# Performance work log

Measured on AMD Instinct MI355X. Metric: run time of the kernel, lower is better.

The kernel has to match this reference:

```python
"""Hybrid streaming-encoder residual block (DEPTH post-norm layers).

Each layer: one combined input projection of the residual stream x whose columns
are partitioned between two parallel head groups (Hymba style):
  group A: HGRN2 gated linear recurrence with state expansion (4 heads, 128x128 state)
  group B: mLSTM matrix memory (4 heads, qk dim 64, v dim 128), stabilised chunkwise form
Head-group outputs are normalised, gated, concatenated and mapped by one output
projection; DeepNorm post-LN residual x <- LN(alpha*x + mixer(x)); then a SwiGLU FFN
with the same DeepNorm post-LN; then a gated per-layer input embedding is added.

Inputs:  x (BATCH, SEQ, D_MODEL) float32, p (DEPTH, BATCH, SEQ, 256) float32, weights.
Output:  (BATCH, SEQ, D_MODEL).
"""
import jax, jax.numpy as jnp
from jax import lax

D_MODEL = 1024
BATCH = 4
SEQ = 8192
DEPTH = 1

CHUNK = 64
PLE_DIM = 256
HG_HEADS = 4
HG_DK = 128
HG_DV = (D_MODEL // 2) // HG_HEADS
HG_WIDTH = HG_HEADS * HG_DV
ML_HEADS = 4
ML_DV = (D_MODEL // 2) // ML_HEADS
ML_DQK = ML_DV // 2
ML_WIDTH = ML_HEADS * ML_DV
MIX_WIDTH = HG_WIDTH + ML_WIDTH
CONV_K = 4
D_FF = ((8 * D_MODEL + 3 * 256 - 1) // (3 * 256)) * 256
ALPHA = float((2 * DEPTH) ** 0.25)
BETA = float((8 * DEPTH) ** -0.25)
LN_EPS = 1e-5
RMS_EPS = 1e-6
ML_I_BIAS = -2.0
ML_F_BIAS_LO = 3.0
ML_F_BIAS_HI = 6.0
PROJ_SIZES = (
    HG_HEADS * HG_DK,
    HG_HEADS * HG_DK,
    HG_WIDTH,
    HG_WIDTH,
    ML_HEADS * ML_DQK,
    ML_HEADS * ML_DQK,
    ML_WIDTH,
    ML_WIDTH,
    ML_HEADS,
    ML_HEADS,
)
PROJ_WIDTH = sum(PROJ_SIZES)


def _split_cols(u):
    idx, acc = [], 0
    for s in PROJ_SIZES[:-1]:
        acc += s
        idx.append(acc)
    return jnp.split(u, idx, axis=-1)


def layer_norm(x, g, b):
    xf = x.astype(jnp.float32)
    mu = jnp.mean(xf, -1, keepdims=True)
    var = jnp.mean(jnp.square(xf - mu), -1, keepdims=True)
    return ((xf - mu) * lax.rsqrt(var + LN_EPS)).astype(x.dtype) * g + b


def head_rms_norm(h, g):
    hf = h.astype(jnp.float32)
    hf = hf * lax.rsqrt(jnp.mean(hf * hf, -1, keepdims=True) + RMS_EPS)
    B, S, H, Dh = h.shape
    return hf.reshape(B, S, H * Dh).astype(g.dtype) * g


def causal_conv(x, w, b):
    S = x.shape[1]
    xp = jnp.pad(x, ((0, 0), (CONV_K - 1, 0), (0, 0)))
    out = xp[:, 0:S] * w[0]
    for k in range(1, CONV_K):
        out = out + xp[:, k:k + S] * w[k]
    return out + b


def to_chunks(t):
    B, S, H, D = t.shape
    return t.reshape(B, S // CHUNK, CHUNK, H, D).transpose(1, 0, 3, 2, 4)


def gate_chunks(t):
    B, S, H = t.shape
    return t.reshape(B, S // CHUNK, CHUNK, H).transpose(1, 0, 3, 2)


def from_chunks(t):
    N, B, H, C, D = t.shape
    return t.transpose(1, 0, 3, 2, 4).reshape(B, N * C, H, D)


def hgrn2_mixer(q, log_f, k, v):
    """HGRN2: S_t = diag(f_t) S_{t-1} + k_t outer v_t (k_t = 1 - f_t); o_t = S_t^T q_t.
    q, log_f, k: [B,S,H,DK]; v: [B,S,H,DV] -> [B,S,H,DV]. Chunkwise, exact."""
    B, S, H, DK = q.shape
    DV = v.shape[-1]
    mask = jnp.tril(jnp.ones((CHUNK, CHUNK), dtype=bool))[:, :, None]

    def step(state, inp):
        q_, g_, k_, v_ = inp
        b = jnp.cumsum(g_, axis=2)
        diff = b[:, :, :, None, :] - b[:, :, None, :, :]
        decay = jnp.exp(jnp.where(mask, diff, -jnp.inf))
        scores = jnp.einsum('bhtd,bhsd,bhtsd->bhts', q_, k_, decay)
        o_intra = jnp.einsum('bhts,bhsv->bhtv', scores, v_)
        o_inter = jnp.einsum('bhtd,bhdv->bhtv', q_ * jnp.exp(b), state)
        b_last = b[:, :, -1:, :]
        k_dec = k_ * jnp.exp(b_last - b)
        new_state = jnp.exp(b_last[:, :, 0, :])[..., None] * state + jnp.einsum('bhsd,bhsv->bhdv', k_dec, v_)
        return new_state, o_intra + o_inter

    state0 = jnp.zeros((B, H, DK, DV), jnp.float32)
    _, o = lax.scan(step, state0, (to_chunks(q), to_chunks(log_f), to_chunks(k), to_chunks(v)))
    return from_chunks(o).astype(v.dtype)


def mlstm_mixer(q, k, v, i_pre, log_f):
    """mLSTM: C_t = f_t C_{t-1} + i_t k_t v_t^T, n_t = f_t n_{t-1} + i_t k_t,
    h_t = (q_t^T C_t) / max(|n_t . q_t|, 1), i_t = exp(i_pre), f_t = sigmoid.
    Stabilised with running max m (state kept scaled by exp(-m)); chunkwise-parallel.
    q,k: [B,S,H,DQK]; v: [B,S,H,DV]; i_pre, log_f: [B,S,H] -> [B,S,H,DV]."""
    B, S, H, DQK = q.shape
    DV = v.shape[-1]
    q = q * (DQK ** -0.5)
    mask = jnp.tril(jnp.ones((CHUNK, CHUNK), dtype=bool))

    def step(carry, inp):
        C_st, n_st, m_st = carry
        q_, k_, v_, ig, lf = inp
        g = jnp.cumsum(lf, axis=-1)
        dmat = g[..., :, None] - g[..., None, :] + ig[..., None, :]
        dmat = jnp.where(mask, dmat, -jnp.inf)
        m_inter = g + m_st[..., None]
        m_t = jnp.maximum(m_inter, jnp.max(dmat, -1))
        w_intra = jnp.exp(dmat - m_t[..., None])
        w_inter = jnp.exp(m_inter - m_t)
        qk = jnp.einsum('bhtd,bhsd->bhts', q_, k_) * w_intra
        num = jnp.einsum('bhts,bhsv->bhtv', qk, v_) + w_inter[..., None] * jnp.einsum('bhtd,bhdv->bhtv', q_, C_st)
        den = jnp.sum(qk, -1) + w_inter * jnp.einsum('bhtd,bhd->bht', q_, n_st)
        h = num / jnp.maximum(jnp.abs(den), jnp.exp(-m_t))[..., None]
        g_last = g[..., -1]
        a = g_last[..., None] - g + ig
        m_new = jnp.maximum(g_last + m_st, jnp.max(a, -1))
        ws = jnp.exp(a - m_new[..., None])
        w_old = jnp.exp(g_last + m_st - m_new)
        C_new = w_old[..., None, None] * C_st + jnp.einsum('bhs,bhsd,bhsv->bhdv', ws, k_, v_)
        n_new = w_old[..., None] * n_st + jnp.einsum('bhs,bhsd->bhd', ws, k_)
        return (C_new, n_new, m_new), h

    carry0 = (jnp.zeros((B, H, DQK, DV), jnp.float32),
              jnp.zeros((B, H, DQK), jnp.float32),
              jnp.zeros((B, H), jnp.float32))
    _, h = lax.scan(step, carry0, (to_chunks(q), to_chunks(k), to_chunks(v),
                                   gate_chunks(i_pre), gate_chunks(log_f)))
    return from_chunks(h).astype(v.dtype)


def setup_inputs(seed: int = 0) -> dict:
    key = jax.random.key(seed)
    ks = jax.random.split(key, 20)
    f32 = jnp.float32
    nrm = lambda k, shape, scale: jax.random.normal(k, shape, f32) * scale
    x = nrm(ks[0], (BATCH, SEQ, D_MODEL), 1.0)
    p = nrm(ks[1], (DEPTH, BATCH, SEQ, PLE_DIM), 1.0)
    w_in = nrm(ks[2], (DEPTH, D_MODEL, PROJ_WIDTH), D_MODEL ** -0.5)
    b_in = nrm(ks[3], (DEPTH, PROJ_WIDTH), 0.02)
    ig_off = PROJ_WIDTH - 2 * ML_HEADS
    fg_off = PROJ_WIDTH - ML_HEADS
    b_in = b_in.at[:, ig_off:fg_off].add(ML_I_BIAS)
    b_in = b_in.at[:, fg_off:].add(jnp.linspace(ML_F_BIAS_LO, ML_F_BIAS_HI, ML_HEADS, dtype=f32))
    hg_lb_logits = nrm(ks[4], (DEPTH + 1, HG_HEADS * HG_DK), 0.5)
    ml_conv_w = nrm(ks[5], (DEPTH, CONV_K, 2 * ML_HEADS * ML_DQK), CONV_K ** -0.5)
    ml_conv_b = nrm(ks[6], (DEPTH, 2 * ML_HEADS * ML_DQK), 0.02)
    hg_norm_g = 1.0 + nrm(ks[7], (DEPTH, HG_WIDTH), 0.02)
    ml_norm_g = 1.0 + nrm(ks[8], (DEPTH, ML_WIDTH), 0.02)
    w_out = nrm(ks[9], (DEPTH, MIX_WIDTH, D_MODEL), BETA * MIX_WIDTH ** -0.5)
    ln1_g = 1.0 + nrm(ks[10], (DEPTH, D_MODEL), 0.02)
    ln1_b = nrm(ks[11], (DEPTH, D_MODEL), 0.02)
    w_ffn_gate = nrm(ks[12], (DEPTH, D_MODEL, D_FF), D_MODEL ** -0.5)
    w_ffn_up = nrm(ks[13], (DEPTH, D_MODEL, D_FF), D_MODEL ** -0.5)
    w_ffn_down = nrm(ks[14], (DEPTH, D_FF, D_MODEL), BETA * D_FF ** -0.5)
    ln2_g = 1.0 + nrm(ks[15], (DEPTH, D_MODEL), 0.02)
    ln2_b = nrm(ks[16], (DEPTH, D_MODEL), 0.02)
    ple_w_proj = nrm(ks[17], (DEPTH, PLE_DIM, D_MODEL), PLE_DIM ** -0.5)
    ple_w_gate = nrm(ks[18], (DEPTH, D_MODEL, D_MODEL), D_MODEL ** -0.5)
    ple_b_gate = nrm(ks[19], (DEPTH, D_MODEL), 0.02)
    return {"x": x, "p": p, "w_in": w_in, "b_in": b_in, "hg_lb_logits": hg_lb_logits,
            "ml_conv_w": ml_conv_w, "ml_conv_b": ml_conv_b, "hg_norm_g": hg_norm_g,
            "ml_norm_g": ml_norm_g, "w_out": w_out, "ln1_g": ln1_g, "ln1_b": ln1_b,
            "w_ffn_gate": w_ffn_gate, "w_ffn_up": w_ffn_up, "w_ffn_down": w_ffn_down,
            "ln2_g": ln2_g, "ln2_b": ln2_b, "ple_w_proj": ple_w_proj,
            "ple_w_gate": ple_w_gate, "ple_b_gate": ple_b_gate}


def reference(x, p, w_in, b_in, hg_lb_logits, ml_conv_w, ml_conv_b, hg_norm_g, ml_norm_g,
              w_out, ln1_g, ln1_b, w_ffn_gate, w_ffn_up, w_ffn_down, ln2_g, ln2_b,
              ple_w_proj, ple_w_gate, ple_b_gate):
    B, S, _ = x.shape
    lower_bounds = jnp.cumsum(jax.nn.softmax(hg_lb_logits.astype(jnp.float32), axis=0), axis=0)
    for i in range(DEPTH):
        u = x @ w_in[i] + b_in[i]
        hq, hf, hv, hgate, mq, mk, mv, mo, mig, mfg = _split_cols(u)

        lb = lower_bounds[i]
        log_f = jnp.logaddexp(jnp.log(lb), jnp.log1p(-lb) + jax.nn.log_sigmoid(hf.astype(jnp.float32)))
        k_hg = -jnp.expm1(log_f)
        o_hg = hgrn2_mixer(jax.nn.silu(hq).reshape(B, S, HG_HEADS, HG_DK),
                           log_f.reshape(B, S, HG_HEADS, HG_DK),
                           k_hg.reshape(B, S, HG_HEADS, HG_DK),
                           hv.reshape(B, S, HG_HEADS, HG_DV))
        o_hg = head_rms_norm(o_hg, hg_norm_g[i]) * jax.nn.silu(hgate)

        qk_c = jax.nn.silu(causal_conv(jnp.concatenate([mq, mk], -1), ml_conv_w[i], ml_conv_b[i]))
        mq_c, mk_c = jnp.split(qk_c, 2, axis=-1)
        h_ml = mlstm_mixer(mq_c.reshape(B, S, ML_HEADS, ML_DQK),
                           mk_c.reshape(B, S, ML_HEADS, ML_DQK),
                           mv.reshape(B, S, ML_HEADS, ML_DV),
                           mig.astype(jnp.float32),
                           jax.nn.log_sigmoid(mfg.astype(jnp.float32)))
        o_ml = head_rms_norm(h_ml, ml_norm_g[i]) * jax.nn.sigmoid(mo)

        mix = jnp.concatenate([o_hg, o_ml], -1) @ w_out[i]
        x = layer_norm(ALPHA * x + mix, ln1_g[i], ln1_b[i])

        ffn = (jax.nn.silu(x @ w_ffn_gate[i]) * (x @ w_ffn_up[i])) @ w_ffn_down[i]
        x = layer_norm(ALPHA * x + ffn, ln2_g[i], ln2_b[i])

        x = x + jax.nn.sigmoid(x @ ple_w_gate[i] + ple_b_gate[i]) * (p[i] @ ple_w_proj[i])
    return x
```

## Files before the change

kernel.hip:

```cpp
#include <hip/hip_runtime.h>
#include <cstdio>
#include <cstdint>


#ifndef MK_N_LAUNCHES
#define MK_N_LAUNCHES 1
#endif

namespace pg8 {
#define PG8_LAS __attribute__((address_space(3)))
typedef unsigned short bf16_t;
typedef short bf16x8 __attribute__((ext_vector_type(8)));
typedef float f32x4 __attribute__((ext_vector_type(4)));
typedef float f32x2 __attribute__((ext_vector_type(2)));
typedef unsigned u32x4 __attribute__((ext_vector_type(4)));
typedef unsigned u32x2 __attribute__((ext_vector_type(2)));
constexpr int BM = 256, BK = 64, HALF = 128, HTB = HALF * BK * 2, STAGE_BYTES = 8 * HTB, NXCD = 8, WGM = 8;

__host__ __device__ __forceinline__ int lds_byte(int r, int c) { const int st = (r >> 4) * 2 + (c >> 5), rr = r & 15, cc = c & 31, ob = rr * 64 + cc * 2; return st * 1024 + (ob ^ (((ob >> 9) & 1) << 5)); }
__host__ __device__ __forceinline__ void stage_rc(int b, int& R, int& C) { const int st = b / 1024, sb = b % 1024, swz = sb ^ (((sb >> 9) & 1) << 5); R = (st >> 1) * 16 + swz / 64; C = (st & 1) * 32 + (swz % 64) / 2; }
__host__ __device__ __forceinline__ int perm32(int rho) { const int n = rho >> 4, i = rho & 15; return 8 * (i >> 2) + 4 * n + (i & 3); }

struct Unit { int pm, pn; };
struct Gemm { const bf16_t* A; const bf16_t* Bt; int M, N, K; };

struct StaticOrder {
    int nM, nN, nwg, G, c;
    __host__ __device__ void init(int M, int N, int G_, int c_) { nM = M / BM; nN = N / BM; nwg = nM * nN; G = G_; c = c_; }
    __host__ __device__ bool next(int i, Unit& u) const {
        const long L = (long)i * G + c; if (L >= nwg) return false;
        int wgid = (int)L; { const int q = nwg / NXCD, r = nwg % NXCD, xcd = wgid % NXCD, off = wgid / NXCD; wgid = (xcd < r ? xcd * (q + 1) : r * (q + 1) + (xcd - r) * q) + off; }
        const int nig = WGM * nN, gid = wgid / nig, fm = gid * WGM, gsz = (nM - fm) < WGM ? (nM - fm) : WGM;
        u.pm = fm + ((wgid % nig) % gsz); u.pn = (wgid % nig) / gsz; return true;
    }
    __device__ __forceinline__ void a_ready(const Unit&) const {}
    __device__ __forceinline__ void done(const Unit&) const {}
};

typedef __bf16 bf16v2_t __attribute__((ext_vector_type(2)));
__device__ __forceinline__ unsigned cvt_pk_bf16(float lo, float hi) { const f32x2 v = {lo, hi}; return __builtin_bit_cast(unsigned, __builtin_convertvector(v, bf16v2_t)); }

template <class Epi, class Sched, bool ALIGN_EPI = false, bool SP2 = false>
__device__ __forceinline__ void gemm_phase(PG8_LAS unsigned char* lds, const Gemm g, const Sched& S, const Epi& E) {
    const int tid = threadIdx.x, wid = __builtin_amdgcn_readfirstlane(tid >> 6), lane = tid & 63, wr = wid >> 2, wc = wid & 3, fr = lane & 15, fq = lane >> 4;
    const int K = g.K, nt = K / BK;
    unsigned voffA[2], voffB[2];
#pragma unroll
    for (int i = 0; i < 2; ++i) { int R, C; stage_rc(tid * 16 + i * 8192, R, C); const int Rb = Epi::PERM ? ((R & ~31) + perm32(R & 31)) : R;
        voffA[i] = (unsigned)(R * K + C) * 2u; voffB[i] = (unsigned)(Rb * K + C) * 2u; }
    const size_t kstep = (size_t)(BK * 2);
    const size_t hstep = (size_t)HALF * K * 2;
    const size_t tstep = 2 * hstep;
    const unsigned ldsw = (unsigned)wid * 1024u;
    const int aoff = lds_byte(wr * 64 + fr, fq * 8), boff = lds_byte(wc * 32 + fr, fq * 8);
#define PG8_SA(b, h) (((b) * 2 + (h)) * HTB)
#define PG8_SB(b, h) ((4 + (b) * 2 + (h)) * HTB)
#define PG8_STAGE(bufoff, gbase, voff) do { _Pragma("unroll") for (int _i = 0; _i < 2; ++_i) \
        __builtin_amdgcn_global_load_lds((const unsigned*)((const char*)(gbase) + (voff)[_i]), (PG8_LAS unsigned*)(lds + (bufoff) + ldsw + _i * 8192), 16, 0, 0); } while (0)
#define PG8_LDA(dst, b, h) do { _Pragma("unroll") for (int m = 0; m < 4; ++m) _Pragma("unroll") for (int k = 0; k < 2; ++k) dst[m][k] = *(const PG8_LAS bf16x8*)(lds + PG8_SA(b, h) + aoff + m * 2048 + k * 1024); } while (0)
#define PG8_LDB(dst, b, h) do { _Pragma("unroll") for (int n = 0; n < 2; ++n) _Pragma("unroll") for (int k = 0; k < 2; ++k) dst[n][k] = *(const PG8_LAS bf16x8*)(lds + PG8_SB(b, h) + boff + n * 2048 + k * 1024); } while (0)
#define PG8_MMA(ai, bj, At, Bt) do { __builtin_amdgcn_s_setprio(1); _Pragma("unroll") for (int m = 0; m < 4; ++m) _Pragma("unroll") for (int n = 0; n < 2; ++n) _Pragma("unroll") for (int k = 0; k < 2; ++k) \
        acc[ai][bj][m][n] = __builtin_amdgcn_mfma_f32_16x16x32_bf16(Bt[n][k], At[m][k], acc[ai][bj][m][n], 0, 0, 0); __builtin_amdgcn_s_setprio(0); } while (0)
#define PG8_WAIT_V(n) asm volatile("s_waitcnt vmcnt(" #n ")" ::: "memory")
#define PG8_WAIT_L(n) asm volatile("s_waitcnt lgkmcnt(" #n ")" ::: "memory")
#define PG8_BAR __builtin_amdgcn_s_barrier()
#define PG8_SCHED __builtin_amdgcn_sched_barrier(0)
    Unit cur, nxt; int ui = 0;
    if (!S.next(0, cur)) return;
    f32x4 acc[2][2][4][2];
#pragma unroll
    for (int a = 0; a < 2; ++a)
#pragma unroll
        for (int b = 0; b < 2; ++b)
#pragma unroll
            for (int m = 0; m < 4; ++m)
#pragma unroll
                for (int n = 0; n < 2; ++n) acc[a][b][m][n] = (f32x4){0.f, 0.f, 0.f, 0.f};
    bf16x8 At[4][2], B0[2][2], B1[2][2];
    const char* cA = (const char*)g.A + (size_t)cur.pm * tstep; const char* cB = (const char*)g.Bt + (size_t)cur.pn * tstep;
    S.a_ready(cur);
    if constexpr (SP2) {
        PG8_STAGE(PG8_SB(0, 0), cB, voffB); PG8_STAGE(PG8_SB(0, 1), cB + hstep, voffB); PG8_STAGE(PG8_SA(0, 0), cA, voffA); PG8_STAGE(PG8_SA(0, 1), cA + hstep, voffA);
        if (wr == 1) PG8_BAR;
        PG8_WAIT_V(2); PG8_BAR;
        PG8_STAGE(PG8_SB(1, 0), cB + kstep, voffB); PG8_STAGE(PG8_SA(1, 0), cA + kstep, voffA); PG8_STAGE(PG8_SB(1, 1), cB + hstep + kstep, voffB);
        PG8_WAIT_V(6); PG8_BAR;
    } else {
        PG8_STAGE(PG8_SB(0, 0), cB, voffB); PG8_STAGE(PG8_SA(0, 0), cA, voffA); PG8_STAGE(PG8_SB(0, 1), cB + hstep, voffB); PG8_STAGE(PG8_SA(0, 1), cA + hstep, voffA);
        if (wr == 1) PG8_BAR;
        PG8_WAIT_V(4); PG8_BAR;
        PG8_STAGE(PG8_SB(1, 0), cB + kstep, voffB); PG8_STAGE(PG8_SA(1, 0), cA + kstep, voffA); PG8_STAGE(PG8_SB(1, 1), cB + hstep + kstep, voffB);
        PG8_WAIT_V(6); PG8_BAR;
    }
    for (;;) {
        const bool has_next = S.next(ui + 1, nxt);
        const char* nA = has_next ? (const char*)g.A + (size_t)nxt.pm * tstep : cA; const char* nB = has_next ? (const char*)g.Bt + (size_t)nxt.pn * tstep : cB;
        for (int t = 0; t < nt; t += 2) {
            const bool last = (t == nt - 2);
            const char* a1 = cA + (size_t)(t + 1) * kstep;
            const char* a2 = last ? nA : cA + (size_t)(t + 2) * kstep; const char* b2 = last ? nB : cB + (size_t)(t + 2) * kstep;
            const char* a3 = a2 + kstep; const char* b3 = b2 + kstep;
            if (last && has_next) S.a_ready(nxt);
            if constexpr (SP2) {
            PG8_LDB(B0, 0, 0); PG8_LDB(B1, 0, 1); PG8_SCHED; PG8_LDA(At, 0, 0); PG8_STAGE(PG8_SA(1, 1), a1 + hstep, voffA);
            PG8_WAIT_V(8); PG8_WAIT_L(0); PG8_BAR; PG8_MMA(0, 0, At, B0); PG8_MMA(0, 1, At, B1); PG8_BAR; PG8_SCHED;
            PG8_LDA(At, 0, 1); PG8_STAGE(PG8_SB(0, 0), b2, voffB); PG8_STAGE(PG8_SB(0, 1), b2 + hstep, voffB); PG8_STAGE(PG8_SA(0, 0), a2, voffA);
            PG8_WAIT_V(8); PG8_WAIT_L(0); PG8_BAR; PG8_MMA(1, 0, At, B0); PG8_MMA(1, 1, At, B1); PG8_BAR; PG8_SCHED;
            PG8_LDB(B0, 1, 0); PG8_LDB(B1, 1, 1); PG8_SCHED; PG8_LDA(At, 1, 0); PG8_STAGE(PG8_SA(0, 1), a2 + hstep, voffA);
            PG8_WAIT_V(8); PG8_WAIT_L(0); PG8_BAR; PG8_MMA(0, 0, At, B0); PG8_MMA(0, 1, At, B1); PG8_BAR; PG8_SCHED;
            PG8_LDA(At, 1, 1); PG8_STAGE(PG8_SB(1, 0), b3, voffB); PG8_STAGE(PG8_SB(1, 1), b3 + hstep, voffB); PG8_STAGE(PG8_SA(1, 0), a3, voffA);
            PG8_WAIT_V(8); PG8_WAIT_L(0); PG8_BAR; PG8_MMA(1, 0, At, B0); PG8_MMA(1, 1, At, B1); PG8_BAR; PG8_SCHED;
            } else {
            PG8_LDB(B0, 0, 0); PG8_SCHED; PG8_LDA(At, 0, 0); PG8_STAGE(PG8_SA(1, 1), a1 + hstep, voffA);
            PG8_WAIT_L(8); PG8_BAR; PG8_WAIT_L(0); PG8_MMA(0, 0, At, B0); PG8_BAR; PG8_SCHED;
            PG8_LDB(B1, 0, 1); PG8_STAGE(PG8_SB(0, 0), b2, voffB);
            PG8_BAR; PG8_WAIT_L(0); PG8_MMA(0, 1, At, B1); PG8_BAR;
            PG8_LDA(At, 0, 1); PG8_STAGE(PG8_SA(0, 0), a2, voffA);
            PG8_BAR; PG8_WAIT_L(0); PG8_MMA(1, 0, At, B0); PG8_BAR; PG8_SCHED;
            PG8_STAGE(PG8_SB(0, 1), b2 + hstep, voffB);
            PG8_WAIT_V(6); PG8_BAR; PG8_MMA(1, 1, At, B1); PG8_BAR;
            PG8_LDB(B0, 1, 0); PG8_SCHED; PG8_LDA(At, 1, 0); PG8_STAGE(PG8_SA(0, 1), a2 + hstep, voffA);
            PG8_WAIT_L(8); PG8_BAR; PG8_WAIT_L(0); PG8_MMA(0, 0, At, B0); PG8_BAR; PG8_SCHED;
            PG8_LDB(B1, 1, 1); PG8_STAGE(PG8_SB(1, 0), b3, voffB);
            PG8_BAR; PG8_WAIT_L(0); PG8_MMA(0, 1, At, B1); PG8_BAR;
            PG8_LDA(At, 1, 1); PG8_STAGE(PG8_SA(1, 0), a3, voffA);
            PG8_BAR; PG8_WAIT_L(0); PG8_MMA(1, 0, At, B0); PG8_BAR; PG8_SCHED;
            PG8_STAGE(PG8_SB(1, 1), b3 + hstep, voffB);
            PG8_WAIT_V(6); PG8_BAR; PG8_MMA(1, 1, At, B1); PG8_BAR;
            }
        }
        if constexpr (ALIGN_EPI) { if (wr == 0) PG8_BAR; }
        E(acc, cur, wr, wc, fr, fq); S.done(cur);
        if (!has_next) break;
#pragma unroll
        for (int a = 0; a < 2; ++a)
#pragma unroll
            for (int b = 0; b < 2; ++b)
#pragma unroll
                for (int m = 0; m < 4; ++m)
#pragma unroll
                    for (int n = 0; n < 2; ++n) acc[a][b][m][n] = (f32x4){0.f, 0.f, 0.f, 0.f};
        cur = nxt; cA = nA; cB = nB; ++ui;
        if constexpr (ALIGN_EPI) { if (wr == 1) PG8_BAR; }
    }
    PG8_WAIT_V(0);
    if constexpr (!ALIGN_EPI) { if (wr == 0) PG8_BAR; }
    PG8_BAR;
#undef PG8_SA
#undef PG8_SB
#undef PG8_STAGE
#undef PG8_LDA
#undef PG8_LDB
#undef PG8_MMA
#undef PG8_WAIT_V
#undef PG8_WAIT_L
#undef PG8_BAR
#undef PG8_SCHED
}
}

#ifndef PG8_SP2
#define PG8_SP2 true
#endif
#ifndef PG8_ALIGN
#define PG8_ALIGN true
#endif

constexpr int NWAVES = 8;
constexpr int NPHASE = 9;
constexpr int N_LAUNCHES = MK_N_LAUNCHES;
constexpr int BATCH = 4, SEQ = 8192, D = 1024, M = BATCH * SEQ, PLE = 256, FF = 2816;
constexpr int PROJW = 3592, NIN = 3584;
constexpr int NGU = 2 * FF;
constexpr size_t MiB0 = 1u << 20;
constexpr float ALPHA = 1.189207115002721f;
constexpr float LN_EPS = 1e-5f, RMS_EPS = 1e-6f;
constexpr size_t UO_Q = 0, UO_K = 32 * MiB0, UO_V = 64 * MiB0, UO_G = 96 * MiB0, UO_MQ = 128 * MiB0, UO_MK = 144 * MiB0, UO_MV = 160 * MiB0, UO_MO = 192 * MiB0;
constexpr int C_HQ = 0, C_HF = 512, C_HV = 1024, C_HG = 1536, C_MQ = 2048, C_MK = 2304, C_MV = 2560, C_MO = 3072;

constexpr size_t MiB = 1u << 20;
constexpr size_t WS_CTL = 0, CTL_ZERO_BYTES = 1 * MiB;
constexpr int CW_BAR = 4096;
constexpr size_t CTL_CS_GU = 64 * 1024, CTL_BW_GU = CTL_CS_GU + NGU * 4, CTL_CS_PG = CTL_BW_GU + NGU * 4, CTL_BW_PG = CTL_CS_PG + D * 4;
static_assert(CTL_BW_PG + D * 4 <= 128 * 1024, "ctl vectors");
constexpr size_t CTL_ST1 = 256 * 1024, CTL_ST2 = 512 * 1024;
static_assert(CTL_ST2 + (size_t)M * 8 <= CTL_ZERO_BYTES, "ctl stats");
constexpr size_t WS_OML = 1 * MiB;
constexpr size_t WS_WIN = 2 * MiB;
constexpr size_t WS_WOUT = 9 * MiB;
constexpr size_t WS_WGU = 11 * MiB;
constexpr size_t WS_WDN = 22 * MiB;
constexpr size_t WS_WPG = 28 * MiB;
constexpr size_t WS_WPP = 30 * MiB;
constexpr size_t WS_GATES = 31 * MiB;
constexpr size_t WS_XB = 32 * MiB;
constexpr size_t WS_PB = 96 * MiB;
constexpr size_t WS_U = 112 * MiB;
constexpr size_t WS_LOGF = 336 * MiB;
constexpr size_t WS_ER = 400 * MiB;
constexpr size_t WS_EL = 401 * MiB;
constexpr size_t WS_ASC = 402 * MiB;
constexpr size_t WS_MLS = 403 * MiB;
constexpr size_t WS_MLN = 404 * MiB;
constexpr size_t WS_HGS = 408 * MiB;
constexpr size_t WS_MLC = 440 * MiB;
constexpr size_t WS_HGI = 456 * MiB;
constexpr size_t WS_MLCI = 488 * MiB;
constexpr size_t WS_MLNI = 504 * MiB;
constexpr size_t WS_MLI = 505 * MiB;
constexpr size_t WS_END = 506 * MiB;

constexpr int RING_OFF = 0, RING_BYTES = 131072;
constexpr int LDS_BYTES = 163840;
constexpr int LDSCTL_OFF = LDS_BYTES - 1024, MISC_OFF = LDSCTL_OFF + 320;

#define GAS __attribute__((address_space(1)))
#define LAS __attribute__((address_space(3)))
typedef unsigned short bf16;
typedef unsigned v4u __attribute__((ext_vector_type(4)));
typedef unsigned v2u __attribute__((ext_vector_type(2)));
typedef float f32x4 __attribute__((ext_vector_type(4)));
typedef float f32x2 __attribute__((ext_vector_type(2)));
typedef GAS unsigned gu32;
#define RLX_AGENT __ATOMIC_RELAXED, __HIP_MEMORY_SCOPE_AGENT
#define LDS_WAIT() asm volatile("s_waitcnt lgkmcnt(0)" ::: "memory")
#define VM_WAIT() asm volatile("s_waitcnt vmcnt(0)" ::: "memory")
__device__ __forceinline__ unsigned f2bf(float f) { unsigned u = __builtin_bit_cast(unsigned, f); return (u + 0x7fffu + ((u >> 16) & 1u)) >> 16; }
__device__ __forceinline__ unsigned pk2(float lo, float hi) { return f2bf(lo) | (f2bf(hi) << 16); }
__device__ __forceinline__ float bf2f(unsigned short b) { return __builtin_bit_cast(float, (unsigned)b << 16); }
__device__ __forceinline__ float bflo(unsigned w) { return __builtin_bit_cast(float, w << 16); }
__device__ __forceinline__ float bfhi(unsigned w) { return __builtin_bit_cast(float, w & 0xffff0000u); }
__device__ __forceinline__ float fsigmoid(float x) { return __builtin_amdgcn_rcpf(1.0f + __expf(-x)); }
__device__ __forceinline__ float fsilu(float x) { return x * fsigmoid(x); }
__device__ __forceinline__ float wave_sum(float v) {
#pragma unroll
    for (int o = 1; o < 64; o <<= 1) v += __shfl_xor(v, o);
    return v;
}

#define XB_TMO      128
#define XB_XCNT(j)  (256  + 64 * (j))
#define XB_XSUB(j)  (1280 + 64 * (j))
#define XB_XGEN(j)  (2304 + 64 * (j))
#define XB_TOP      3328
#define XB_TOPGEN   3392
#define XCD_BAR_WORDS 3456
#define XB_SPIN_CAP (1u << 22)
__device__ __forceinline__ unsigned xb_ld(unsigned* p)              { return __hip_atomic_load(p, __ATOMIC_RELAXED, __HIP_MEMORY_SCOPE_AGENT); }
__device__ __forceinline__ unsigned xb_add(unsigned* p, unsigned v) { return __hip_atomic_fetch_add(p, v, __ATOMIC_RELAXED, __HIP_MEMORY_SCOPE_AGENT); }
__device__ __forceinline__ unsigned xb_xcc_id() { return (unsigned)__builtin_amdgcn_s_getreg((3 << 11) | 20) & 0xFu; }
#define XB_SPIN(cond, bar) do { unsigned _sp = 0; while (cond) { __builtin_amdgcn_s_sleep(1); \
    if ((++_sp & 255u) == 0u) { if (xb_ld(&(bar)[XB_TMO])) break; if (_sp > XB_SPIN_CAP) { atomicAdd(&(bar)[XB_TMO], 1u); break; } } } } while (0)
struct XcdBarrier { unsigned* bar; unsigned x; volatile LAS unsigned* st; };
__device__ __forceinline__ XcdBarrier xcd_barrier_post(unsigned* bar, volatile LAS unsigned* st) {
    XcdBarrier b; b.bar = bar; b.x = xb_xcc_id(); b.st = st;
    if (threadIdx.x == 0) (void)xb_add(&bar[XB_XCNT(b.x)], 1u);
    return b;
}
__device__ __forceinline__ void xcd_barrier_complete(unsigned* bar, unsigned x, unsigned& nloc, unsigned& nx) {
    const unsigned G = gridDim.x * gridDim.y * gridDim.z;
    unsigned sum, cnt, mine, sp = 0u;
    for (;;) {
        sum = 0u; cnt = 0u; mine = 0u;
#pragma unroll
        for (unsigned j = 0; j < 16; ++j) { const unsigned c = xb_ld(&bar[XB_XCNT(j)]); sum += c; cnt += (c > 0u) ? 1u : 0u; mine = (j == x) ? c : mine; }
        if (sum == G) break;
        __builtin_amdgcn_s_sleep(1);
        if ((++sp & 255u) == 0u) { if (xb_ld(&bar[XB_TMO])) break; if (sp > XB_SPIN_CAP) { atomicAdd(&bar[XB_TMO], 1u); break; } }
    }
    nloc = mine > 0u ? mine : 1u; nx = cnt > 0u ? cnt : 1u;
}
__device__ __forceinline__ void xcd_barrier(const XcdBarrier& b) {
    asm volatile("s_waitcnt vmcnt(0)" ::: "memory");
    __syncthreads();
    if (threadIdx.x == 0) {
        unsigned* bar = b.bar;
        __builtin_amdgcn_s_waitcnt(0);
        unsigned nloc = b.st[0], nx = b.st[1];
        if (nloc == 0u) { xcd_barrier_complete(bar, b.x, nloc, nx); b.st[0] = nloc; b.st[1] = nx; }
        const unsigned old = xb_add(&bar[XB_XSUB(b.x)], 1u);
        const unsigned gen = old / nloc;
        if (old + 1u == (gen + 1u) * nloc) {
            __builtin_amdgcn_fence(__ATOMIC_RELEASE, "agent");
            asm volatile("s_waitcnt vmcnt(0)" ::: "memory");
            const unsigned og = xb_add(&bar[XB_TOP], 1u);
            const unsigned tg = og / nx;
            if (og + 1u == (tg + 1u) * nx) xb_add(&bar[XB_TOPGEN], 1u);
            else XB_SPIN(xb_ld(&bar[XB_TOPGEN]) == tg, bar);
            __builtin_amdgcn_fence(__ATOMIC_ACQUIRE, "agent");
            xb_add(&bar[XB_XGEN(b.x)], 1u);
            asm volatile("s_waitcnt vmcnt(0)" ::: "memory");
        } else {
            XB_SPIN(xb_ld(&bar[XB_XGEN(b.x)]) == gen, bar);
            __builtin_amdgcn_fence(__ATOMIC_ACQUIRE, "agent");
            asm volatile("s_waitcnt vmcnt(0)" ::: "memory");
        }
    }
    __syncthreads();
}

using pg8::Unit; using pg8::cvt_pk_bf16; using pg8::HALF; using pg8::BM;
#define HF_DPP(x, ctrl) __builtin_bit_cast(float, __builtin_amdgcn_update_dpp(0, __builtin_bit_cast(int, (x)), (ctrl), 0xF, 0xF, true))
struct EpiInProj {
    static constexpr bool PERM = true;
    bf16* U; bf16* EQ; float* ER; float* EL; const float* bias; const float* oml;
    __device__ __forceinline__ void operator()(const f32x4 (&acc)[2][2][4][2], const Unit& u, int wr, int wc, int fr, int fq) const {
        const int row0 = u.pm * BM + wr * 64 + fr, col0 = u.pn * BM + wc * 32 + 8 * fq;
        const int pn = u.pn;
        const int type = (pn < 4) ? 3 : (pn < 6) ? 0 : (pn < 8) ? 1 : (pn < 12) ? 0 : 2;
        if (type != 3) {
            f32x4 bv[2][2];
#pragma unroll
            for (int bj = 0; bj < 2; ++bj)
#pragma unroll
                for (int n = 0; n < 2; ++n) bv[bj][n] = *(const f32x4*)(bias + col0 + bj * HALF + 4 * n);
            const size_t tbase = (pn < 6) ? UO_V : (pn < 8) ? UO_G : (pn == 8) ? UO_MQ : (pn == 9) ? UO_MK : (pn < 12) ? UO_MV : UO_MO;
            const bool narrow = (pn == 8) || (pn == 9);
            const int hpair = narrow ? 0 : 2 * (pn & 1);
            bf16* dst[2];
#pragma unroll
            for (int bj = 0; bj < 2; ++bj) { const int head = narrow ? (2 * bj + (wc >> 1)) : (hpair + bj); const int colh = narrow ? ((wc & 1) * 32 + 8 * fq) : (wc * 32 + 8 * fq);
                dst[bj] = (bf16*)((char*)U + tbase) + (size_t)head * M * (narrow ? 64 : 128) + colh; }
            const int W = narrow ? 64 : 128;
#pragma unroll
            for (int ai = 0; ai < 2; ++ai)
#pragma unroll
                for (int m = 0; m < 4; ++m) { const size_t row = (size_t)(row0 + ai * HALF + m * 16);
#pragma unroll
                    for (int bj = 0; bj < 2; ++bj) { f32x4 v0 = acc[ai][bj][m][0] + bv[bj][0], v1 = acc[ai][bj][m][1] + bv[bj][1];
                        if (type == 1) {
#pragma unroll
                            for (int j = 0; j < 4; ++j) { v0[j] = fsilu(v0[j]); v1[j] = fsilu(v1[j]); }
                        } else if (type == 2) {
#pragma unroll
                            for (int j = 0; j < 4; ++j) { v0[j] = fsigmoid(v0[j]); v1[j] = fsigmoid(v1[j]); }
                        }
                        pg8::u32x4 w; w.x = cvt_pk_bf16(v0[0], v0[1]); w.y = cvt_pk_bf16(v0[2], v0[3]); w.z = cvt_pk_bf16(v1[0], v1[1]); w.w = cvt_pk_bf16(v1[2], v1[3]);
                        *(pg8::u32x4*)(dst[bj] + row * W) = w; } }
        } else {
            const int ch = wc * 32 + 8 * fq;
#pragma unroll
            for (int ai = 0; ai < 2; ++ai) { const int cidx = u.pm * 4 + ai * 2 + wr;
#pragma unroll
                for (int n = 0; n < 2; ++n) { const size_t hoff = ((size_t)pn * M + (size_t)(row0 + ai * HALF)) * 128 + ch + 4 * n;
                    hf_block(acc[ai][1][0][n], acc[ai][1][1][n], acc[ai][1][2][n], acc[ai][1][3][n], acc[ai][0][0][n], acc[ai][0][1][n], acc[ai][0][2][n], acc[ai][0][3][n],
                             pn * 128 + ch + 4 * n, (bf16*)((char*)U + UO_Q) + hoff, (bf16*)((char*)U + UO_K) + hoff, cidx, fr); } }
        }
    }
    static __device__ __forceinline__ float hf_total(float scanv) {
        float o = scanv - HF_DPP(scanv, 0x111);
        o += HF_DPP(o, 0x128); o += HF_DPP(o, 0x124); o += HF_DPP(o, 0x122); o += HF_DPP(o, 0x121); return o; }
    __device__ __forceinline__ void hf_block(const f32x4& a0, const f32x4& a1, const f32x4& a2, const f32x4& a3, const f32x4& q0, const f32x4& q1, const f32x4& q2, const f32x4& q3, int c, bf16* uqp, bf16* ukp, int cidx, int fr) const {
        const f32x4 bv = *(const f32x4*)(bias + C_HF + c), ov = *(const f32x4*)(oml + c), bq = *(const f32x4*)(bias + C_HQ + c);
        f32x4 k0, k1, k2, k3, l0, l1, l2, l3;
#define HF_SCAN { x += HF_DPP(x, 0x111); x += HF_DPP(x, 0x112); x += HF_DPP(x, 0x114); x += HF_DPP(x, 0x118); }
#define HF_BC(v) hf_total(v)
#define HF_ONE(A, KK, LL) _Pragma("unroll") for (int j = 0; j < 4; ++j) { const float k = ov[j] * fsigmoid(-(A[j] + bv[j])); KK[j] = k; float x = __logf(1.0f - k); \
            HF_SCAN LL[j] = x; }
        HF_ONE(a0, k0, l0) __builtin_amdgcn_sched_barrier(0); HF_ONE(a1, k1, l1) __builtin_amdgcn_sched_barrier(0); HF_ONE(a2, k2, l2) __builtin_amdgcn_sched_barrier(0); HF_ONE(a3, k3, l3) __builtin_amdgcn_sched_barrier(0);
#undef HF_ONE
        f32x4 t0, t1, t2, t3;
#pragma unroll
        for (int j = 0; j < 4; ++j) { t0[j] = HF_BC(l0[j]); t1[j] = HF_BC(l1[j]); t2[j] = HF_BC(l2[j]); t3[j] = HF_BC(l3[j]); }
        const f32x4 r = t0 + t1, bl = r + t2 + t3;
        const f32x4 b0 = l0, b1 = l1 + t0, b2 = l2 + r, b3 = l3 + r + t2;
#define HF_ST(B, KK, QQ, M) { f32x4 e, kt; _Pragma("unroll") for (int j = 0; j < 4; ++j) { e[j] = fsilu(QQ[j] + bq[j]) * __expf(B[j] - r[j]); kt[j] = KK[j] * __expf(r[j] - B[j]); } \
            pg8::u32x2 we, wk; we.x = cvt_pk_bf16(e[0], e[1]); we.y = cvt_pk_bf16(e[2], e[3]); wk.x = cvt_pk_bf16(kt[0], kt[1]); wk.y = cvt_pk_bf16(kt[2], kt[3]); \
            *(pg8::u32x2*)(uqp + (size_t)(M) * 16 * 128) = we; *(pg8::u32x2*)(ukp + (size_t)(M) * 16 * 128) = wk; }
        HF_ST(b0, k0, q0, 0) __builtin_amdgcn_sched_barrier(0); HF_ST(b1, k1, q1, 1) __builtin_amdgcn_sched_barrier(0); HF_ST(b2, k2, q2, 2) __builtin_amdgcn_sched_barrier(0); HF_ST(b3, k3, q3, 3) __builtin_amdgcn_sched_barrier(0);
#undef HF_ST
        if (fr == 0) { f32x4 er, el;
#pragma unroll
            for (int j = 0; j < 4; ++j) { er[j] = __expf(r[j]); el[j] = __expf(bl[j] - r[j]); }
            *(f32x4*)(ER + (size_t)cidx * 512 + c) = er; *(f32x4*)(EL + (size_t)cidx * 512 + c) = el; }
    }
};
struct EpiOutProj {
    static constexpr bool PERM = true;
    const bf16* X; bf16* YB; float* ST;
    __device__ __forceinline__ void operator()(const f32x4 (&acc)[2][2][4][2], const Unit& u, int wr, int wc, int fr, int fq) const {
        const int row0 = u.pm * BM + wr * 64 + fr, col0 = u.pn * BM + wc * 32 + 8 * fq;
#pragma unroll
        for (int ai = 0; ai < 2; ++ai) {
            pg8::u32x4 xw[4][2];
#pragma unroll
            for (int m = 0; m < 4; ++m)
#pragma unroll
                for (int bj = 0; bj < 2; ++bj) xw[m][bj] = __builtin_nontemporal_load((const pg8::u32x4*)(X + (size_t)(row0 + ai * HALF + m * 16) * D + col0 + bj * HALF));
#pragma unroll
            for (int m = 0; m < 4; ++m) { const size_t row = (size_t)(row0 + ai * HALF + m * 16); const size_t off = row * D + col0; float s = 0.f, q = 0.f;
#pragma unroll
                for (int bj = 0; bj < 2; ++bj) { const pg8::u32x4 x = xw[m][bj];
                    const f32x4 x0 = {bflo(x.x), bfhi(x.x), bflo(x.y), bfhi(x.y)}, x1 = {bflo(x.z), bfhi(x.z), bflo(x.w), bfhi(x.w)};
                    const f32x4 v0 = x0 * ALPHA + acc[ai][bj][m][0], v1 = x1 * ALPHA + acc[ai][bj][m][1];
                    pg8::u32x4 w; w.x = cvt_pk_bf16(v0[0], v0[1]); w.y = cvt_pk_bf16(v0[2], v0[3]); w.z = cvt_pk_bf16(v1[0], v1[1]); w.w = cvt_pk_bf16(v1[2], v1[3]);
                    *(pg8::u32x4*)(YB + off + bj * HALF) = w;
                    s += (v0[0] + v0[1]) + (v0[2] + v0[3]) + (v1[0] + v1[1]) + (v1[2] + v1[3]);
                    q += (v0[0] * v0[0] + v0[1] * v0[1]) + (v0[2] * v0[2] + v0[3] * v0[3]) + (v1[0] * v1[0] + v1[1] * v1[1]) + (v1[2] * v1[2] + v1[3] * v1[3]); }
                s += __shfl_xor(s, 16); s += __shfl_xor(s, 32); q += __shfl_xor(q, 16); q += __shfl_xor(q, 32);
                if (fq == 0) { atomicAdd(ST + 2 * row, s); atomicAdd(ST + 2 * row + 1, q); } }
            asm volatile("" ::: "memory"); }
    }
};
struct EpiGateUp {
    static constexpr bool PERM = true;
    bf16* H; const float* ST; const float* cs; const float* bw;
    __device__ __forceinline__ void operator()(const f32x4 (&acc)[2][2][4][2], const Unit& u, int wr, int wc, int fr, int fq) const {
        const int row0 = u.pm * BM + wr * 64 + fr, cw = wc * 32 + 8 * fq;
        const int bcol = u.pn * BM + cw;
        f32x4 cg[2], cu[2], bg[2], bu[2];
#pragma unroll
        for (int n = 0; n < 2; ++n) { cg[n] = *(const f32x4*)(cs + bcol + 4 * n); cu[n] = *(const f32x4*)(cs + bcol + HALF + 4 * n); bg[n] = *(const f32x4*)(bw + bcol + 4 * n); bu[n] = *(const f32x4*)(bw + bcol + HALF + 4 * n); }
#pragma unroll
        for (int ai = 0; ai < 2; ++ai)
#pragma unroll
            for (int m = 0; m < 4; ++m) { const size_t row = (size_t)(row0 + ai * HALF + m * 16);
                const f32x2 st = *(const f32x2*)(ST + 2 * row); const float mu = st.x * (1.0f / D), var = st.y * (1.0f / D) - mu * mu, r = rsqrtf(fmaxf(var, 0.f) + LN_EPS);
                f32x4 hv[2];
#pragma unroll
                for (int n = 0; n < 2; ++n) {
#pragma unroll
                    for (int j = 0; j < 4; ++j) { const float g = r * (acc[ai][0][m][n][j] - mu * cg[n][j]) + bg[n][j]; const float up = r * (acc[ai][1][m][n][j] - mu * cu[n][j]) + bu[n][j]; hv[n][j] = fsilu(g) * up; } }
                pg8::u32x4 w; w.x = cvt_pk_bf16(hv[0][0], hv[0][1]); w.y = cvt_pk_bf16(hv[0][2], hv[0][3]); w.z = cvt_pk_bf16(hv[1][0], hv[1][1]); w.w = cvt_pk_bf16(hv[1][2], hv[1][3]);
                *(pg8::u32x4*)(H + row * FF + u.pn * HALF + cw) = w; }
    }
};
struct EpiDown {
    static constexpr bool PERM = true;
    bf16* YB; const float* ST1; float* ST2; const float* g1; const float* b1;
    __device__ __forceinline__ void operator()(const f32x4 (&acc)[2][2][4][2], const Unit& u, int wr, int wc, int fr, int fq) const {
        const int row0 = u.pm * BM + wr * 64 + fr, col0 = u.pn * BM + wc * 32 + 8 * fq;
        f32x4 gv[2][2], bv[2][2];
#pragma unroll
        for (int bj = 0; bj < 2; ++bj)
#pragma unroll
            for (int n = 0; n < 2; ++n) { gv[bj][n] = *(const f32x4*)(g1 + col0 + bj * HALF + 4 * n); bv[bj][n] = *(const f32x4*)(b1 + col0 + bj * HALF + 4 * n); }
#pragma unroll
        for (int ai = 0; ai < 2; ++ai) {
            pg8::u32x4 yw[4][2]; f32x2 st[4];
#pragma unroll
            for (int m = 0; m < 4; ++m) { const size_t row = (size_t)(row0 + ai * HALF + m * 16); st[m] = *(const f32x2*)(ST1 + 2 * row);
#pragma unroll
                for (int bj = 0; bj < 2; ++bj) yw[m][bj] = *(const pg8::u32x4*)(YB + row * D + col0 + bj * HALF); }
#pragma unroll
            for (int m = 0; m < 4; ++m) { const size_t row = (size_t)(row0 + ai * HALF + m * 16); const size_t off = row * D + col0; float s = 0.f, q = 0.f;
                const float mu = st[m].x * (1.0f / D), var = st[m].y * (1.0f / D) - mu * mu, r = rsqrtf(fmaxf(var, 0.f) + LN_EPS);
#pragma unroll
                for (int bj = 0; bj < 2; ++bj) { const pg8::u32x4 y = yw[m][bj];
                    const f32x4 y0 = {bflo(y.x), bfhi(y.x), bflo(y.y), bfhi(y.y)}, y1 = {bflo(y.z), bfhi(y.z), bflo(y.w), bfhi(y.w)};
                    const f32x4 x0 = (y0 - mu) * r * gv[bj][0] + bv[bj][0], x1 = (y1 - mu) * r * gv[bj][1] + bv[bj][1];
                    const f32x4 v0 = x0 * ALPHA + acc[ai][bj][m][0], v1 = x1 * ALPHA + acc[ai][bj][m][1];
                    pg8::u32x4 w; w.x = cvt_pk_bf16(v0[0], v0[1]); w.y = cvt_pk_bf16(v0[2], v0[3]); w.z = cvt_pk_bf16(v1[0], v1[1]); w.w = cvt_pk_bf16(v1[2], v1[3]);
                    *(pg8::u32x4*)(YB + off + bj * HALF) = w;
                    s += (v0[0] + v0[1]) + (v0[2] + v0[3]) + (v1[0] + v1[1]) + (v1[2] + v1[3]);
                    q += (v0[0] * v0[0] + v0[1] * v0[1]) + (v0[2] * v0[2] + v0[3] * v0[3]) + (v1[0] * v1[0] + v1[1] * v1[1]) + (v1[2] * v1[2] + v1[3] * v1[3]); }
                s += __shfl_xor(s, 16); s += __shfl_xor(s, 32); q += __shfl_xor(q, 16); q += __shfl_xor(q, 32);
                if (fq == 0) { atomicAdd(ST2 + 2 * row, s); atomicAdd(ST2 + 2 * row + 1, q); } }
            asm volatile("" ::: "memory"); }
    }
};
struct EpiPleP {
    static constexpr bool PERM = true;
    pg8::u32x4* SCR;
    __device__ __forceinline__ void operator()(const f32x4 (&acc)[2][2][4][2], const Unit& u, int wr, int wc, int fr, int fq) const {
        pg8::u32x4* slab = SCR + (size_t)(u.pm * 4 + u.pn) * 8192 + threadIdx.x;
#pragma unroll
        for (int ai = 0; ai < 2; ++ai)
#pragma unroll
            for (int m = 0; m < 4; ++m)
#pragma unroll
                for (int bj = 0; bj < 2; ++bj) { const f32x4 v0 = acc[ai][bj][m][0], v1 = acc[ai][bj][m][1];
                    pg8::u32x4 w; w.x = cvt_pk_bf16(v0[0], v0[1]); w.y = cvt_pk_bf16(v0[2], v0[3]); w.z = cvt_pk_bf16(v1[0], v1[1]); w.w = cvt_pk_bf16(v1[2], v1[3]);
                    slab[((ai * 4 + m) * 2 + bj) * 512] = w; }
    }
};
struct EpiFinal {
    static constexpr bool PERM = true;
    float* OUT; const bf16* YB; const pg8::u32x4* SCR; const float* ST2; const float* g2; const float* b2; const float* cs; const float* bw; const float* bgate;
    __device__ __forceinline__ void operator()(const f32x4 (&acc)[2][2][4][2], const Unit& u, int wr, int wc, int fr, int fq) const {
        const int row0 = u.pm * BM + wr * 64 + fr, col0 = u.pn * BM + wc * 32 + 8 * fq;
        const pg8::u32x4* slab = SCR + (size_t)(u.pm * 4 + u.pn) * 8192 + threadIdx.x;
        float mu[2][4], rr[2][4];
#pragma unroll
        for (int ai = 0; ai < 2; ++ai)
#pragma unroll
            for (int m = 0; m < 4; ++m) { const size_t row = (size_t)(row0 + ai * HALF + m * 16);
                const f32x2 st = *(const f32x2*)(ST2 + 2 * row); const float mean = st.x * (1.0f / D), var = st.y * (1.0f / D) - mean * mean; mu[ai][m] = mean; rr[ai][m] = rsqrtf(fmaxf(var, 0.f) + LN_EPS); }
#pragma unroll
        for (int bj = 0; bj < 2; ++bj) { const int c = col0 + bj * HALF;
            f32x4 gv[2], bv[2], cv[2], wv[2];
#pragma unroll
            for (int n = 0; n < 2; ++n) { gv[n] = *(const f32x4*)(g2 + c + 4 * n); bv[n] = *(const f32x4*)(b2 + c + 4 * n); cv[n] = *(const f32x4*)(cs + c + 4 * n); wv[n] = *(const f32x4*)(bw + c + 4 * n) + *(const f32x4*)(bgate + c + 4 * n); }
#pragma unroll
            for (int ai = 0; ai < 2; ++ai) {
#pragma unroll
                for (int m = 0; m < 4; ++m) { const size_t off = (size_t)(row0 + ai * HALF + m * 16) * D + c;
                    const pg8::u32x4 yw = *(const pg8::u32x4*)(YB + off), pw = __builtin_nontemporal_load(slab + ((ai * 4 + m) * 2 + bj) * 512);
                    const f32x4 y[2] = {{bflo(yw.x), bfhi(yw.x), bflo(yw.y), bfhi(yw.y)}, {bflo(yw.z), bfhi(yw.z), bflo(yw.w), bfhi(yw.w)}};
                    const f32x4 pp[2] = {{bflo(pw.x), bfhi(pw.x), bflo(pw.y), bfhi(pw.y)}, {bflo(pw.z), bfhi(pw.z), bflo(pw.w), bfhi(pw.w)}};
                    const float mean = mu[ai][m], r = rr[ai][m];
#pragma unroll
                    for (int n = 0; n < 2; ++n) { const f32x4 x2 = (y[n] - mean) * r * gv[n] + bv[n]; f32x4 o;
#pragma unroll
                        for (int j = 0; j < 4; ++j) { const float gp = r * (acc[ai][bj][m][n][j] - mean * cv[n][j]) + wv[n][j]; o[j] = x2[j] + fsigmoid(gp) * pp[n][j]; }
                        __builtin_nontemporal_store(o, (f32x4*)(OUT + off + 4 * n)); } }
                asm volatile("" ::: "memory"); } }
    }
};

struct Frame {
    LAS unsigned char* lds;
    int tid, lane, wave, vcu, G;
};

template <int MAP>
__device__ __forceinline__ void p0_transpose_item(const float* W, int K, int ldw, int nblk, bf16* WT, const float* gk, const float* bk, float* cs, float* bw, LAS float* scr, int item, int lane) {
    const int kb = item / nblk, nb = item % nblk, k0 = 64 * kb, n0 = 32 * nb;
#pragma unroll 8
    for (int i = 0; i < 32; ++i) { const int kk = 2 * i + (lane >> 5); scr[kk * 33 + (lane & 31)] = __builtin_nontemporal_load(W + (size_t)(k0 + kk) * ldw + n0 + (lane & 31)); }
    LDS_WAIT(); asm volatile("" ::: "memory");
    const int c = lane & 7;
    float gs[8], bs[8];
#pragma unroll
    for (int e = 0; e < 8; ++e) { gs[e] = gk ? gk[k0 + 8 * c + e] : 1.0f; bs[e] = bk ? bk[k0 + 8 * c + e] : 0.0f; }
#pragma unroll
    for (int j = 0; j < 4; ++j) { const int n = (lane >> 3) + 8 * j; const LAS float* s = scr + (8 * c) * 33 + n;
        float w[8]; float sb = 0.f;
#pragma unroll
        for (int e = 0; e < 8; ++e) { const float raw = s[e * 33]; sb += bs[e] * raw; w[e] = raw * gs[e]; }
        v4u o; o.x = pk2(w[0], w[1]); o.y = pk2(w[2], w[3]); o.z = pk2(w[4], w[5]); o.w = pk2(w[6], w[7]);
        const int ng = n0 + n;
        const int row = (MAP == 0) ? ng : (MAP == 3) ? ((ng < 512) ? ((ng >> 7) * 256 + (ng & 127)) : (ng < 1024) ? (((ng - 512) >> 7) * 256 + 128 + (ng & 127)) : ng)
                                     : ((ng >> 7) * 256 + (ng & 127) + (MAP == 2 ? 128 : 0));
        *(GAS v4u*)(WT + (size_t)row * K + k0 + 8 * c) = o;
        if (cs) {
            float sc = (bflo(o.x) + bfhi(o.x)) + (bflo(o.y) + bfhi(o.y)) + (bflo(o.z) + bfhi(o.z)) + (bflo(o.w) + bfhi(o.w));
            sc += __shfl_xor(sc, 1); sc += __shfl_xor(sc, 2); sc += __shfl_xor(sc, 4);
            sb += __shfl_xor(sb, 1); sb += __shfl_xor(sb, 2); sb += __shfl_xor(sb, 4);
            if (c == 0) { atomicAdd(cs + row, sc); atomicAdd(bw + row, sb); }
        } }
    LDS_WAIT(); asm volatile("" ::: "memory");
}

struct Args { const float* in[20]; float* out; unsigned char* ws; int ph_lo, ph_hi, flags, pad; };

__device__ __forceinline__ void p0_prologue(const Frame& F, const Args& a) {
    unsigned char* ws = a.ws;
    LAS float* scr = (LAS float*)(F.lds + RING_OFF + F.wave * 16384);
    const int gw = F.vcu * NWAVES + F.wave, NGW = F.G * NWAVES;
    const float* w_in = a.in[2]; const float* w_out = a.in[9]; const float* wg = a.in[12]; const float* wu = a.in[13]; const float* wd = a.in[14]; const float* wpp = a.in[17]; const float* wpg = a.in[18];
    const float* ln1_g = a.in[10]; const float* ln1_b = a.in[11]; const float* ln2_g = a.in[15]; const float* ln2_b = a.in[16];
    float* cs_gu = (float*)(ws + WS_CTL + CTL_CS_GU); float* bw_gu = (float*)(ws + WS_CTL + CTL_BW_GU); float* cs_pg = (float*)(ws + WS_CTL + CTL_CS_PG); float* bw_pg = (float*)(ws + WS_CTL + CTL_BW_PG);
    constexpr int I_IN = (D / 64) * (NIN / 32), I_OUT = (D / 64) * (D / 32), I_G = (D / 64) * (FF / 32), I_DN = (FF / 64) * (D / 32), I_PG = I_OUT, I_PP = (PLE / 64) * (D / 32);
    constexpr int NITEMS = I_IN + I_OUT + 2 * I_G + I_DN + I_PG + I_PP;
    for (int it = gw; it < NITEMS; it += NGW) {
        int r = it;
        if (r < I_IN) { p0_transpose_item<3>(w_in, D, PROJW, NIN / 32, (bf16*)(ws + WS_WIN), nullptr, nullptr, nullptr, nullptr, scr, r, F.lane); continue; } r -= I_IN;
        if (r < I_OUT) { p0_transpose_item<0>(w_out, D, D, D / 32, (bf16*)(ws + WS_WOUT), nullptr, nullptr, nullptr, nullptr, scr, r, F.lane); continue; } r -= I_OUT;
        if (r < I_G) { p0_transpose_item<1>(wg, D, FF, FF / 32, (bf16*)(ws + WS_WGU), ln1_g, ln1_b, cs_gu, bw_gu, scr, r, F.lane); continue; } r -= I_G;
        if (r < I_G) { p0_transpose_item<2>(wu, D, FF, FF / 32, (bf16*)(ws + WS_WGU), ln1_g, ln1_b, cs_gu, bw_gu, scr, r, F.lane); continue; } r -= I_G;
        if (r < I_DN) { p0_transpose_item<0>(wd, FF, D, D / 32, (bf16*)(ws + WS_WDN), nullptr, nullptr, nullptr, nullptr, scr, r, F.lane); continue; } r -= I_DN;
        if (r < I_PG) { p0_transpose_item<0>(wpg, D, D, D / 32, (bf16*)(ws + WS_WPG), ln2_g, ln2_b, cs_pg, bw_pg, scr, r, F.lane); continue; } r -= I_PG;
        p0_transpose_item<0>(wpp, PLE, D, D / 32, (bf16*)(ws + WS_WPP), nullptr, nullptr, nullptr, nullptr, scr, r, F.lane);
    }
    if (gw == 0) { const float* lg = a.in[4]; float* oml = (float*)(ws + WS_OML);
        for (int c = F.lane; c < 512; c += 64) { const float l0 = lg[c], l1 = lg[512 + c]; const float mx = fmaxf(l0, l1); const float e0 = __expf(l0 - mx), e1 = __expf(l1 - mx); oml[c] = e1 / (e0 + e1); } }
    {
        const float* x = a.in[0]; const float* p = a.in[1]; const float* b_in = a.in[3];
        bf16* XB = (bf16*)(ws + WS_XB); bf16* PB = (bf16*)(ws + WS_PB); float* GATES = (float*)(ws + WS_GATES);
        f32x4 wl[2][8][2];
#pragma unroll
        for (int j = 0; j < 2; ++j)
#pragma unroll
            for (int e = 0; e < 8; ++e) { const float* wp = w_in + (size_t)(8 * F.lane + 512 * j + e) * PROJW + NIN; wl[j][e][0] = *(const f32x4*)wp; wl[j][e][1] = *(const f32x4*)(wp + 4); }
        const float bsel = b_in[NIN + (F.lane >> 3)];
        f32x4 na[2][2], npv;
        { const int m0 = gw < M ? gw : 0; const float* xr = x + (size_t)m0 * D;
#pragma unroll
          for (int j = 0; j < 2; ++j) { na[j][0] = __builtin_nontemporal_load((const f32x4*)(xr + 8 * F.lane + 512 * j)); na[j][1] = __builtin_nontemporal_load((const f32x4*)(xr + 8 * F.lane + 512 * j + 4)); }
          npv = __builtin_nontemporal_load((const f32x4*)(p + (size_t)m0 * PLE + 4 * F.lane)); }
        for (int m = gw; m < M; m += NGW) {
            f32x4 ca[2][2]; const f32x4 pv = npv;
#pragma unroll
            for (int j = 0; j < 2; ++j) { ca[j][0] = na[j][0]; ca[j][1] = na[j][1]; }
            { const int mn = (m + NGW < M) ? (m + NGW) : m; const float* xr = x + (size_t)mn * D;
#pragma unroll
              for (int j = 0; j < 2; ++j) { na[j][0] = __builtin_nontemporal_load((const f32x4*)(xr + 8 * F.lane + 512 * j)); na[j][1] = __builtin_nontemporal_load((const f32x4*)(xr + 8 * F.lane + 512 * j + 4)); }
              npv = __builtin_nontemporal_load((const f32x4*)(p + (size_t)mn * PLE + 4 * F.lane)); }
            f32x4 g0 = {0.f, 0.f, 0.f, 0.f}, g1 = {0.f, 0.f, 0.f, 0.f};
#pragma unroll
            for (int j = 0; j < 2; ++j) { const f32x4 a0 = ca[j][0], a1 = ca[j][1];
                v4u o; o.x = pk2(a0[0], a0[1]); o.y = pk2(a0[2], a0[3]); o.z = pk2(a1[0], a1[1]); o.w = pk2(a1[2], a1[3]);
                *(GAS v4u*)(XB + (size_t)m * D + 8 * F.lane + 512 * j) = o;
#pragma unroll
                for (int e = 0; e < 4; ++e) { g0 += wl[j][e][0] * a0[e]; g1 += wl[j][e][1] * a0[e]; g0 += wl[j][4 + e][0] * a1[e]; g1 += wl[j][4 + e][1] * a1[e]; } }
            const bool b5 = (F.lane & 32) != 0, b4 = (F.lane & 16) != 0, b3 = (F.lane & 8) != 0;
            float k4[4];
#pragma unroll
            for (int e = 0; e < 4; ++e) { const float keep = b5 ? g1[e] : g0[e], send = b5 ? g0[e] : g1[e]; k4[e] = keep + __shfl_xor(send, 32); }
            float k2[2];
#pragma unroll
            for (int e = 0; e < 2; ++e) { const float keep = b4 ? k4[2 + e] : k4[e], send = b4 ? k4[e] : k4[2 + e]; k2[e] = keep + __shfl_xor(send, 16); }
            float k1; { const float keep = b3 ? k2[1] : k2[0], send = b3 ? k2[0] : k2[1]; k1 = keep + __shfl_xor(send, 8); }
            k1 += __shfl_xor(k1, 4); k1 += __shfl_xor(k1, 2); k1 += __shfl_xor(k1, 1);
            if ((F.lane & 7) == 0) GATES[(size_t)m * 8 + (F.lane >> 3)] = k1 + bsel;
            v2u po; po.x = pk2(pv[0], pv[1]); po.y = pk2(pv[2], pv[3]);
            *(GAS v2u*)(PB + (size_t)m * PLE + 4 * F.lane) = po;
        }
    }
}

namespace mx {
typedef short s16x4 __attribute__((ext_vector_type(4)));
typedef short bf16x8 __attribute__((ext_vector_type(8)));
typedef short v4i16_t __attribute__((ext_vector_type(4)));
constexpr int NCH = 8;
constexpr int NSC = SEQ / (64 * NCH);
constexpr int NUNIT = 16 * NSC;
constexpr int L_QT = 0, L_KT = 16384, L_V = 32768, L_G = 49152, L_IMG = 65536  , L_XT = 131072, L_PART = 140288  ;
constexpr int XT_STRIDE = 144;
__device__ __forceinline__ unsigned off_b(unsigned row, unsigned ch) { return 256u * row + 16u * (ch ^ (((row & 3) << 2) | ((row >> 2) & 3))); }
__device__ __forceinline__ unsigned row_addr16(unsigned lane, unsigned rb, unsigned s) { return off_b((lane & 15) + 16 * rb, 4 * s + (lane >> 4)); }
__device__ __forceinline__ unsigned tr_addr16(unsigned lane, unsigned c, unsigned ks, unsigned t) { const unsigned g = lane >> 4, q = (lane & 15) >> 2, p = lane & 3;
    return off_b(32 * ks + 8 * g + 4 * t + q, 2 * c + (p >> 1)) + 8 * (p & 1); }
__device__ __forceinline__ unsigned perm_addr16(unsigned lane, unsigned rb, unsigned ks, unsigned half) { const unsigned g = lane >> 4;
    return off_b((lane & 15) + 16 * rb, 4 * ks + 2 * half + (g >> 1)) + 8 * (g & 1); }
__device__ __forceinline__ bf16x8 ld128(LAS unsigned char* L, unsigned off) { return *(const LAS bf16x8*)(L + off); }
__device__ __forceinline__ s16x4 ld64(LAS unsigned char* L, unsigned off) { return *(const LAS s16x4*)(L + off); }
__device__ __forceinline__ s16x4 ldtr(LAS unsigned char* L, unsigned off) { return __builtin_bit_cast(s16x4, __builtin_amdgcn_ds_read_tr16_b64_v4i16((LAS v4i16_t*)(L + off))); }
using pg8::cvt_pk_bf16;
__device__ __forceinline__ bf16x8 cat(s16x4 lo, s16x4 hi) { return (bf16x8){lo[0], lo[1], lo[2], lo[3], hi[0], hi[1], hi[2], hi[3]}; }
__device__ __forceinline__ bf16x8 pack8(const f32x4& a, const f32x4& b) { v4u w; w.x = cvt_pk_bf16(a[0], a[1]); w.y = cvt_pk_bf16(a[2], a[3]); w.z = cvt_pk_bf16(b[0], b[1]); w.w = cvt_pk_bf16(b[2], b[3]); return __builtin_bit_cast(bf16x8, w); }
#define MX_MFMA(a, b, c) __builtin_amdgcn_mfma_f32_16x16x32_bf16((a), (b), (c), 0, 0, 0)

template <int NKS>
__device__ __forceinline__ void x_tile(LAS unsigned char* L, LAS unsigned char* I, int lane, int sb, int tb) {
    f32x4 x = {0.f, 0.f, 0.f, 0.f};
#pragma unroll
    for (int ks = 0; ks < NKS; ++ks) x = MX_MFMA(ld128(I + L_KT, row_addr16(lane, sb, ks)), ld128(I + L_QT, row_addr16(lane, tb, ks)), x);
    const int g = lane >> 4, l15 = lane & 15;
#ifdef DBG_T5
    x = (f32x4){1.f, 1.f, 1.f, 1.f};
#endif
    if (sb == tb) {
#pragma unroll
        for (int i = 0; i < 4; ++i) x[i] = (4 * g + i <= l15) ? x[i] : 0.f;
    }
    v2u w; w.x = cvt_pk_bf16(x[0], x[1]); w.y = cvt_pk_bf16(x[2], x[3]);
    *(LAS v2u*)(L + L_XT + (16 * tb + l15) * XT_STRIDE + (16 * sb + 4 * g) * 2) = w;
}
template <int NKS>
__device__ __forceinline__ void x_all(LAS unsigned char* L, LAS unsigned char* I, int lane, int w) {
    switch (w) {
        case 0: x_tile<NKS>(L, I, lane, 0, 0); x_tile<NKS>(L, I, lane, 2, 3); break;
        case 1: x_tile<NKS>(L, I, lane, 0, 1); x_tile<NKS>(L, I, lane, 3, 3); break;
        case 2: x_tile<NKS>(L, I, lane, 1, 1); break;
        case 3: x_tile<NKS>(L, I, lane, 0, 2); break;
        case 4: x_tile<NKS>(L, I, lane, 1, 2); break;
        case 5: x_tile<NKS>(L, I, lane, 2, 2); break;
        case 6: x_tile<NKS>(L, I, lane, 0, 3); break;
        default: x_tile<NKS>(L, I, lane, 1, 3); break;
    }
}
__device__ __forceinline__ void x_zero(LAS unsigned char* L, int tid) {
    if (tid < 128) { const int which = tid >> 6, e = tid & 63, t = (which ? 32 : 0) + (e >> 2), s = (which ? 48 : 16) + 4 * (e & 3);
        v2u z; z.x = 0u; z.y = 0u; *(LAS v2u*)(L + L_XT + t * XT_STRIDE + s * 2) = z; }
}
__device__ __forceinline__ void out_store(bf16* orow, const f32x4 (&O)[4], const float (&scale)[4], const f32x4& gn, const v2u (&gw)[4]) {
#pragma unroll
    for (int tb = 0; tb < 4; ++tb) { const float r = scale[tb];
        v2u ww; ww.x = cvt_pk_bf16(O[tb][0] * r * gn[0] * bflo(gw[tb].x), O[tb][1] * r * gn[1] * bfhi(gw[tb].x)); ww.y = cvt_pk_bf16(O[tb][2] * r * gn[2] * bflo(gw[tb].y), O[tb][3] * r * gn[3] * bfhi(gw[tb].y));
        *(GAS v2u*)(orow + (size_t)(16 * tb) * D) = ww; }
}
template <bool NT> __device__ __forceinline__ v4u ldg16(const bf16* p) { return NT ? __builtin_nontemporal_load((const v4u*)p) : *(const GAS v4u*)p; }
#define MX_BAR() do { asm volatile("s_waitcnt lgkmcnt(0)" ::: "memory"); __builtin_amdgcn_s_barrier(); asm volatile("" ::: "memory"); } while (0)
constexpr int L_ERL = 144384;
constexpr int L_CW = 146432;
constexpr int L_GT = 148992;
constexpr int L_DEN = 153344;
constexpr int L_NST = 153856;

template <bool FULL>
__device__ __forceinline__ void hg_unit(const Frame& F, const Args& a, int uid) {
    unsigned char* ws = a.ws; LAS unsigned char* L = F.lds;
    const int tid = F.tid, w = F.wave;
    const int b = uid / (4 * NSC), h = (uid / NSC) & 3, sc = uid % NSC;
    const size_t row0 = (size_t)b * SEQ + (size_t)sc * (64 * NCH);
    const bf16* UQ = (const bf16*)(ws + WS_U + UO_Q) + (size_t)h * M * 128; const bf16* UK = (const bf16*)(ws + WS_U + UO_K) + (size_t)h * M * 128;
    const bf16* UV = (const bf16*)(ws + WS_U + UO_V) + (size_t)h * M * 128; const bf16* UG = (const bf16*)(ws + WS_U + UO_G) + (size_t)h * M * 128; const bf16* EQ = (const bf16*)(ws + WS_LOGF) + (size_t)h * M * 128;
    const float* ER = (const float*)(ws + WS_ER); const float* EL = (const float*)(ws + WS_EL);
    float* SST = (float*)(ws + (FULL ? WS_HGI : WS_HGS)) + (size_t)uid * 16384;
    bf16* OB = (bf16*)a.out;
    const int prow0 = tid >> 4, pch = tid & 15, prow1 = prow0 + 32;
    v4u rk[2], rv[2], rq[2], rg[2]; float rer = 0.f;
#define HG_LOAD(c) do { const size_t rowc_ = row0 + 64 * (c); \
        _Pragma("unroll") for (int i2 = 0; i2 < 2; ++i2) { const size_t eo = (rowc_ + (i2 ? prow1 : prow0)) * 128 + 8 * pch; \
            rk[i2] = ldg16<FULL>(UK + eo); rv[i2] = ldg16<FULL>(UV + eo); \
            if (FULL) { rq[i2] = ldg16<true>(UQ + eo); rg[i2] = ldg16<true>(UG + eo); } } \
        if (tid < 256) rer = ((tid < 128) ? ER : EL)[(rowc_ >> 6) * 512 + h * 128 + (tid & 127)]; } while (0)
    HG_LOAD(0);
    f32x4 S[8];
    { const int lane = F.lane;
#pragma unroll
      for (int db = 0; db < 8; ++db) S[db] = FULL ? __builtin_nontemporal_load((const f32x4*)(SST + ((w * 8 + db) * 64 + lane) * 4)) : (f32x4){0.f, 0.f, 0.f, 0.f}; }
    f32x4 gn = {0.f, 0.f, 0.f, 0.f};
    if (FULL) { gn = *(const f32x4*)(a.in[7] + h * 128 + 16 * w + 4 * (F.lane >> 4)); x_zero(L, tid); }
    asm volatile("" : "+v"(gn));
#define HG_WRITE(P) do { LAS unsigned char* I_ = L + (P) * L_IMG; \
        _Pragma("unroll") for (int i2 = 0; i2 < 2; ++i2) { const unsigned o = off_b(i2 ? prow1 : prow0, pch); \
            *(LAS v4u*)(I_ + L_KT + o) = rk[i2]; *(LAS v4u*)(I_ + L_V + o) = rv[i2]; \
            if (FULL) { *(LAS v4u*)(I_ + L_G + o) = rg[i2]; *(LAS v4u*)(I_ + L_QT + o) = rq[i2]; } } \
        if (tid < 256) *(LAS float*)(L + L_ERL + (P) * 1024 + tid * 4) = rer; } while (0)
    HG_WRITE(0); HG_LOAD(1);
    MX_BAR();
    for (int c = 0; c < NCH; ++c) {
        const size_t rowc = row0 + 64 * c; const int p = c & 1;
        int lane = F.lane; asm volatile("" : "+v"(lane));
        const int g = lane >> 4, l15 = lane & 15;
        LAS unsigned char* I = L + p * L_IMG; LAS unsigned char* E = L + L_ERL + p * 1024;
        if (FULL) x_all<4>(L, I, lane, w);
        __builtin_amdgcn_sched_barrier(0);
        if (c < NCH - 1) { HG_WRITE(p ^ 1); if (c < NCH - 2) HG_LOAD(c + 2); }
        __builtin_amdgcn_sched_barrier(0);
#pragma unroll
        for (int db = 0; db < 8; ++db) S[db] *= *(const LAS f32x4*)(E + (16 * db + 4 * g) * 4);
        s16x4 vlo[2], vhi[2];
#pragma unroll
        for (int ks = 0; ks < 2; ++ks) { vlo[ks] = ldtr(I + L_V, tr_addr16(lane, w, ks, 0)); vhi[ks] = ldtr(I + L_V, tr_addr16(lane, w, ks, 1)); }
        f32x4 O[4];
        if (FULL) {
#pragma unroll
            for (int tb = 0; tb < 4; ++tb) O[tb] = (f32x4){0.f, 0.f, 0.f, 0.f};
#pragma unroll
            for (int ks = 0; ks < 4; ++ks) { const bf16x8 sa = pack8(S[2 * ks], S[2 * ks + 1]);
#pragma unroll
                for (int tb = 0; tb < 4; ++tb) O[tb] = MX_MFMA(sa, cat(ld64(I + L_QT, perm_addr16(lane, tb, ks, 0)), ld64(I + L_QT, perm_addr16(lane, tb, ks, 1))), O[tb]); }
        }
#pragma unroll
        for (int db = 0; db < 8; ++db) {
#pragma unroll
            for (int ks = 0; ks < 2; ++ks) S[db] = MX_MFMA(cat(ldtr(I + L_KT, tr_addr16(lane, db, ks, 0)), ldtr(I + L_KT, tr_addr16(lane, db, ks, 1))), cat(vlo[ks], vhi[ks]), S[db]);
            S[db] *= *(const LAS f32x4*)(E + (128 + 16 * db + 4 * g) * 4); }
        MX_BAR();
        if (FULL) {
            v2u gw[4];
#pragma unroll
            for (int tb = 0; tb < 4; ++tb) gw[tb] = *(const LAS v2u*)(I + L_G + off_b(16 * tb + l15, 2 * w + (g >> 1)) + 8 * (g & 1));
#pragma unroll
            for (int tb = 0; tb < 4; ++tb)
#pragma unroll
                for (int ks = 0; ks < 2; ++ks) if (ks <= (tb >> 1))
                    O[tb] = MX_MFMA(cat(vlo[ks], vhi[ks]), *(const LAS bf16x8*)(L + L_XT + (16 * tb + l15) * XT_STRIDE + (32 * ks + 8 * g) * 2), O[tb]);
#pragma unroll
            for (int tb = 0; tb < 4; ++tb) { float ss = (O[tb][0] * O[tb][0] + O[tb][1] * O[tb][1]) + (O[tb][2] * O[tb][2] + O[tb][3] * O[tb][3]);
                ss += __shfl_xor(ss, 16); ss += __shfl_xor(ss, 32);
                if (g == 0) *(LAS float*)(L + L_PART + (p * 512 + w * 64 + 16 * tb + l15) * 4) = ss; }
            MX_BAR();
            float scale[4];
#pragma unroll
            for (int tb = 0; tb < 4; ++tb) { float tot = 0.f;
#pragma unroll
                for (int ww = 0; ww < 8; ++ww) tot += *(const LAS float*)(L + L_PART + (p * 512 + ww * 64 + 16 * tb + l15) * 4);
                scale[tb] = rsqrtf(tot * (1.0f / 128.0f) + RMS_EPS); }
            out_store(OB + (rowc + l15) * D + h * 128 + 16 * w + 4 * g, O, scale, gn, gw);
        }
    }
#undef HG_WRITE
#undef HG_LOAD
    if (!FULL) {
        const int lane = F.lane;
#pragma unroll
        for (int db = 0; db < 8; ++db) *(f32x4*)(SST + ((w * 8 + db) * 64 + lane) * 4) = S[db];
        if (tid < 128) { float pr = 1.f;
            for (int c = 0; c < NCH; ++c) { const size_t cidx = (row0 >> 6) + c; pr *= ER[cidx * 512 + h * 128 + tid] * EL[cidx * 512 + h * 128 + tid]; }
            ((float*)(ws + WS_ASC))[(size_t)uid * 128 + tid] = pr; }
    }
    MX_BAR();
}

template <bool FULL>
__device__ __forceinline__ void ml_unit(const Frame& F, const Args& a, int uid) {
    unsigned char* ws = a.ws; LAS unsigned char* L = F.lds;
    const int tid = F.tid, w = F.wave;
    const int b = uid / (4 * NSC), h = (uid / NSC) & 3, sc = uid % NSC;
    const size_t row0 = (size_t)b * SEQ + (size_t)sc * (64 * NCH);
    const bf16* MQ = (const bf16*)(ws + WS_U + UO_MQ) + (size_t)h * M * 64; const bf16* MK = (const bf16*)(ws + WS_U + UO_MK) + (size_t)h * M * 64;
    const bf16* MV = (const bf16*)(ws + WS_U + UO_MV) + (size_t)h * M * 128; const bf16* MO = (const bf16*)(ws + WS_U + UO_MO) + (size_t)h * M * 128; const float* GATES = (const float*)(ws + WS_GATES);
    float* SST = (float*)(ws + (FULL ? WS_MLCI : WS_MLC)) + (size_t)uid * 8192;
    float* MLS = (float*)(ws + WS_MLS) + (size_t)uid * 4; float* MLN = (float*)(ws + (FULL ? WS_MLNI : WS_MLN)) + (size_t)uid * 64;
    bf16* OB = (bf16*)a.out;
    LAS float* GT = (LAS float*)(L + L_GT); LAS float* CW = (LAS float*)(L + L_CW); LAS float* DEN = (LAS float*)(L + L_DEN); LAS float* NST = (LAS float*)(L + L_NST);
    const int crow = tid >> 3, cch = tid & 7;
    const int prow0 = tid >> 4, pch = tid & 15, prow1 = prow0 + 32;
    v4u xk[4], xq[4], rv[2], rg[2];
#define ML_LOAD(c) do { const long tseq0_ = (long)sc * (64 * NCH) + 64 * (c) + crow - 3; \
        _Pragma("unroll") for (int k = 0; k < 4; ++k) { const long ts = tseq0_ + k; xk[k] = (v4u){0u, 0u, 0u, 0u}; xq[k] = (v4u){0u, 0u, 0u, 0u}; \
            if (ts >= 0) { const size_t eo = ((size_t)b * SEQ + ts) * 64 + 8 * cch; xk[k] = ldg16<FULL>(MK + eo); if (FULL) xq[k] = ldg16<true>(MQ + eo); } } \
        _Pragma("unroll") for (int i2 = 0; i2 < 2; ++i2) { const size_t eo = (row0 + 64 * (c) + (i2 ? prow1 : prow0)) * 128 + 8 * pch; rv[i2] = ldg16<FULL>(MV + eo); if (FULL) rg[i2] = ldg16<true>(MO + eo); } } while (0)
    ML_LOAD(0);
    f32x4 S[4];
    { const int lane = F.lane;
#pragma unroll
      for (int db = 0; db < 4; ++db) S[db] = FULL ? __builtin_nontemporal_load((const f32x4*)(SST + ((w * 4 + db) * 64 + lane) * 4)) : (f32x4){0.f, 0.f, 0.f, 0.f}; }
    if (tid < 64) NST[tid] = FULL ? MLN[tid] : 0.f;
    if (tid >= 64 && tid < 192) { const int cc = tid - 64; const float* cw = a.in[5]; const float* cb = a.in[6]; const int gc = (cc < 64) ? (h * 64 + cc) : (256 + h * 64 + cc - 64);
#pragma unroll
        for (int k = 0; k < 4; ++k) CW[k * 128 + cc] = cw[k * 512 + gc];
        CW[512 + cc] = cb[gc]; }
    f32x4 gn = {0.f, 0.f, 0.f, 0.f};
    if (FULL) { gn = *(const f32x4*)(a.in[8] + h * 128 + 16 * w + 4 * (F.lane >> 4)); x_zero(L, tid); }
    asm volatile("" : "+v"(gn));
    if (w == 7) { const int lane = F.lane;
        float m_run = FULL ? ((const float*)(ws + WS_MLI))[uid] : -1.0e30f, gsum = 0.f;
        float igv[NCH], fgv[NCH];
#pragma unroll
        for (int c = 0; c < NCH; ++c) { igv[c] = GATES[(row0 + 64 * c + lane) * 8 + h]; fgv[c] = GATES[(row0 + 64 * c + lane) * 8 + 4 + h]; }
#pragma unroll
        for (int c = 0; c < NCH; ++c) {
            const float ig = igv[c], fgp = fgv[c];
            float gc = fminf(fgp, 0.f) - __logf(1.0f + __expf(-fabsf(fgp)));
#define ML_DPPF(x, old, ctrl, rmask, bc) __builtin_bit_cast(float, __builtin_amdgcn_update_dpp(__builtin_bit_cast(int, (old)), __builtin_bit_cast(int, (x)), (ctrl), (rmask), 0xF, (bc)))
            gc += ML_DPPF(gc, 0.f, 0x111, 0xF, true); gc += ML_DPPF(gc, 0.f, 0x112, 0xF, true); gc += ML_DPPF(gc, 0.f, 0x114, 0xF, true); gc += ML_DPPF(gc, 0.f, 0x118, 0xF, true);
            gc += ML_DPPF(gc, 0.f, 0x142, 0xA, false); gc += ML_DPPF(gc, 0.f, 0x143, 0xC, false);
            const float av = ig - gc; float amax = av;
            amax = fmaxf(amax, ML_DPPF(amax, amax, 0x111, 0xF, false)); amax = fmaxf(amax, ML_DPPF(amax, amax, 0x112, 0xF, false)); amax = fmaxf(amax, ML_DPPF(amax, amax, 0x114, 0xF, false)); amax = fmaxf(amax, ML_DPPF(amax, amax, 0x118, 0xF, false));
            amax = fmaxf(amax, ML_DPPF(amax, amax, 0x142, 0xA, false)); amax = fmaxf(amax, ML_DPPF(amax, amax, 0x143, 0xC, false));
            amax = __builtin_bit_cast(float, __builtin_amdgcn_readlane(__builtin_bit_cast(int, amax), 63));
#undef ML_DPPF
            const float mu = fmaxf(m_run, amax);
            GT[c * 128 + lane] = __expf(av - mu); GT[c * 128 + 64 + lane] = __expf(-(gc + mu));
            const float gl = __builtin_bit_cast(float, __builtin_amdgcn_readlane(__builtin_bit_cast(int, gc), 63));
            if (lane == 0) { GT[NCH * 128 + 4 * c] = __expf(m_run - mu); }
            m_run = gl + mu; gsum += gl; }
        if (lane == 0) { GT[NCH * 132] = m_run; GT[NCH * 132 + 1] = gsum; } }
    MX_BAR();
#define ML_WRITE(P, CC) do { LAS unsigned char* I_ = L + (P) * L_IMG; \
        const LAS float* cq = CW + 8 * cch; const LAS float* ck = CW + 64 + 8 * cch; \
        const unsigned o = off_b(crow, cch); \
        { f32x4 kacc0 = *(const LAS f32x4*)(ck + 512), kacc1 = *(const LAS f32x4*)(ck + 516); \
          _Pragma("unroll") for (int k = 0; k < 4; ++k) { const f32x4 wk0 = *(const LAS f32x4*)(ck + 128 * k), wk1 = *(const LAS f32x4*)(ck + 128 * k + 4); \
            kacc0[0] += wk0[0] * bflo(xk[k].x); kacc0[1] += wk0[1] * bfhi(xk[k].x); kacc0[2] += wk0[2] * bflo(xk[k].y); kacc0[3] += wk0[3] * bfhi(xk[k].y); \
            kacc1[0] += wk1[0] * bflo(xk[k].z); kacc1[1] += wk1[1] * bfhi(xk[k].z); kacc1[2] += wk1[2] * bflo(xk[k].w); kacc1[3] += wk1[3] * bfhi(xk[k].w); } \
          const float scl = GT[(CC) * 128 + crow]; \
          _Pragma("unroll") for (int e = 0; e < 4; ++e) { kacc0[e] = fsilu(kacc0[e]) * scl; kacc1[e] = fsilu(kacc1[e]) * scl; } \
          *(LAS bf16x8*)(I_ + L_KT + o) = pack8(kacc0, kacc1); } \
        __builtin_amdgcn_sched_barrier(0); \
        if (FULL) { f32x4 qacc0 = *(const LAS f32x4*)(cq + 512), qacc1 = *(const LAS f32x4*)(cq + 516); \
          _Pragma("unroll") for (int k = 0; k < 4; ++k) { const f32x4 wq0 = *(const LAS f32x4*)(cq + 128 * k), wq1 = *(const LAS f32x4*)(cq + 128 * k + 4); \
            qacc0[0] += wq0[0] * bflo(xq[k].x); qacc0[1] += wq0[1] * bfhi(xq[k].x); qacc0[2] += wq0[2] * bflo(xq[k].y); qacc0[3] += wq0[3] * bfhi(xq[k].y); \
            qacc1[0] += wq1[0] * bflo(xq[k].z); qacc1[1] += wq1[1] * bfhi(xq[k].z); qacc1[2] += wq1[2] * bflo(xq[k].w); qacc1[3] += wq1[3] * bfhi(xq[k].w); } \
          _Pragma("unroll") for (int e = 0; e < 4; ++e) { qacc0[e] = fsilu(qacc0[e]) * 0.125f; qacc1[e] = fsilu(qacc1[e]) * 0.125f; } \
          *(LAS bf16x8*)(I_ + L_QT + o) = pack8(qacc0, qacc1); } \
        __builtin_amdgcn_sched_barrier(0); \
        _Pragma("unroll") for (int i2 = 0; i2 < 2; ++i2) { const unsigned o2 = off_b(i2 ? prow1 : prow0, pch); *(LAS v4u*)(I_ + L_V + o2) = rv[i2]; if (FULL) *(LAS v4u*)(I_ + L_G + o2) = rg[i2]; } } while (0)
    ML_WRITE(0, 0); ML_LOAD(1);
    MX_BAR();
    for (int c = 0; c < NCH; ++c) {
        const size_t rowc = row0 + 64 * c; const int p = c & 1;
        int lane = F.lane; asm volatile("" : "+v"(lane));
        const int g = lane >> 4, l15 = lane & 15;
        LAS unsigned char* I = L + p * L_IMG;
        const float wv = GT[NCH * 128 + 4 * c];
        if (FULL) x_all<2>(L, I, lane, w);
        __builtin_amdgcn_sched_barrier(0);
        if (c < NCH - 1) { ML_WRITE(p ^ 1, c + 1); if (c < NCH - 2) ML_LOAD(c + 2); }
        __builtin_amdgcn_sched_barrier(0);
#pragma unroll
        for (int db = 0; db < 4; ++db) S[db] *= wv;
        s16x4 vlo[2], vhi[2];
#pragma unroll
        for (int ks = 0; ks < 2; ++ks) { vlo[ks] = ldtr(I + L_V, tr_addr16(lane, w, ks, 0)); vhi[ks] = ldtr(I + L_V, tr_addr16(lane, w, ks, 1)); }
        __builtin_amdgcn_sched_barrier(0);
        f32x4 O[4];
        if (FULL) {
#pragma unroll
            for (int tb = 0; tb < 4; ++tb) O[tb] = (f32x4){0.f, 0.f, 0.f, 0.f};
#pragma unroll
            for (int ks = 0; ks < 2; ++ks) { const bf16x8 sa = pack8(S[2 * ks], S[2 * ks + 1]);
#pragma unroll
                for (int tb = 0; tb < 4; ++tb) O[tb] = MX_MFMA(sa, cat(ld64(I + L_QT, perm_addr16(lane, tb, ks, 0)), ld64(I + L_QT, perm_addr16(lane, tb, ks, 1))), O[tb]); }
        }
        __builtin_amdgcn_sched_barrier(0);
#pragma unroll
        for (int db = 0; db < 4; ++db)
#pragma unroll
            for (int ks = 0; ks < 2; ++ks) S[db] = MX_MFMA(cat(ldtr(I + L_KT, tr_addr16(lane, db, ks, 0)), ldtr(I + L_KT, tr_addr16(lane, db, ks, 1))), cat(vlo[ks], vhi[ks]), S[db]);
        __builtin_amdgcn_sched_barrier(0);
        if (w == 1) { const int rg = lane >> 3, ch = lane & 7; float cs[8] = {0.f, 0.f, 0.f, 0.f, 0.f, 0.f, 0.f, 0.f};
#pragma unroll
            for (int r8 = 0; r8 < 8; ++r8) { const v4u kv = *(const LAS v4u*)(I + L_KT + off_b(8 * rg + r8, ch));
                cs[0] += bflo(kv.x); cs[1] += bfhi(kv.x); cs[2] += bflo(kv.y); cs[3] += bfhi(kv.y); cs[4] += bflo(kv.z); cs[5] += bfhi(kv.z); cs[6] += bflo(kv.w); cs[7] += bfhi(kv.w); }
#pragma unroll
            for (int e = 0; e < 8; ++e) { cs[e] += __shfl_xor(cs[e], 8); cs[e] += __shfl_xor(cs[e], 16); cs[e] += __shfl_xor(cs[e], 32); }
            if (lane < 8) {
#pragma unroll
                for (int e = 0; e < 8; ++e) NST[(p ^ 1) * 64 + 8 * lane + e] = wv * NST[p * 64 + 8 * lane + e] + cs[e]; } }
        MX_BAR();
        if (FULL) {
            v2u gw[4];
#pragma unroll
            for (int tb = 0; tb < 4; ++tb) gw[tb] = *(const LAS v2u*)(I + L_G + off_b(16 * tb + l15, 2 * w + (g >> 1)) + 8 * (g & 1));
#pragma unroll
            for (int tb = 0; tb < 4; ++tb)
#pragma unroll
                for (int ks = 0; ks < 2; ++ks) if (ks <= (tb >> 1))
                    O[tb] = MX_MFMA(cat(vlo[ks], vhi[ks]), *(const LAS bf16x8*)(L + L_XT + (16 * tb + l15) * XT_STRIDE + (32 * ks + 8 * g) * 2), O[tb]);
            if (w == 1) { float sx = 0.f, qn = 0.f;
#pragma unroll
                for (int ch = 0; ch < 8; ++ch) { const v4u xv = *(const LAS v4u*)(L + L_XT + lane * XT_STRIDE + 16 * ch);
                    if (ch < 2 * ((lane >> 4) + 1)) sx += (bflo(xv.x) + bfhi(xv.x)) + (bflo(xv.y) + bfhi(xv.y)) + (bflo(xv.z) + bfhi(xv.z)) + (bflo(xv.w) + bfhi(xv.w));
                    const v4u qv = *(const LAS v4u*)(I + L_QT + off_b(lane, ch)); const LAS float* nn = NST + p * 64 + 8 * ch;
                    qn += bflo(qv.x) * nn[0] + bfhi(qv.x) * nn[1] + bflo(qv.y) * nn[2] + bfhi(qv.y) * nn[3] + bflo(qv.z) * nn[4] + bfhi(qv.z) * nn[5] + bflo(qv.w) * nn[6] + bfhi(qv.w) * nn[7]; }
                DEN[p * 64 + lane] = sx + wv * qn; }
#pragma unroll
            for (int tb = 0; tb < 4; ++tb) { float ss = (O[tb][0] * O[tb][0] + O[tb][1] * O[tb][1]) + (O[tb][2] * O[tb][2] + O[tb][3] * O[tb][3]);
                ss += __shfl_xor(ss, 16); ss += __shfl_xor(ss, 32);
                if (g == 0) *(LAS float*)(L + L_PART + (p * 512 + w * 64 + 16 * tb + l15) * 4) = ss; }
            MX_BAR();
            float scale[4];
#pragma unroll
            for (int tb = 0; tb < 4; ++tb) { const int t = 16 * tb + l15; float tot = 0.f;
#pragma unroll
                for (int ww = 0; ww < 8; ++ww) tot += *(const LAS float*)(L + L_PART + (p * 512 + ww * 64 + t) * 4);
                const float dd = fmaxf(fabsf(DEN[p * 64 + t]), GT[c * 128 + 64 + t]);
                scale[tb] = rsqrtf(tot * (1.0f / 128.0f) + RMS_EPS * dd * dd); }
            out_store(OB + (rowc + l15) * D + 512 + h * 128 + 16 * w + 4 * g, O, scale, gn, gw);
        }
    }
#undef ML_WRITE
#undef ML_LOAD
    if (!FULL) {
        const int lane = F.lane;
#pragma unroll
        for (int db = 0; db < 4; ++db) *(f32x4*)(SST + ((w * 4 + db) * 64 + lane) * 4) = S[db];
        if (tid < 64) MLN[tid] = NST[tid];
        if (tid == 0) { MLS[0] = GT[NCH * 132 + 1]; MLS[1] = GT[NCH * 132]; }
    }
    MX_BAR();
}

template <bool FULL>
__device__ __forceinline__ void mixer_pass(const Frame& F, const Args& a) {
    if (F.vcu & 1) {
        for (int u = F.vcu; u < NUNIT; u += F.G) ml_unit<FULL>(F, a, u);
        for (int u = F.vcu; u < NUNIT; u += F.G) hg_unit<FULL>(F, a, u);
    } else {
        for (int u = F.vcu; u < NUNIT; u += F.G) hg_unit<FULL>(F, a, u);
        for (int u = F.vcu; u < NUNIT; u += F.G) ml_unit<FULL>(F, a, u);
    }
}
__device__ __forceinline__ void scan_pass(const Frame& F, const Args& a) {
    unsigned char* ws = a.ws;
    const size_t gt = (size_t)F.vcu * (NWAVES * 64) + F.tid, GT = (size_t)F.G * (NWAVES * 64);
    const float* HGS = (const float*)(ws + WS_HGS); const float* MLSt = (const float*)(ws + WS_MLC);
    float* HGI = (float*)(ws + WS_HGI); float* MLCI = (float*)(ws + WS_MLCI); float* MLNI = (float*)(ws + WS_MLNI); float* MLI = (float*)(ws + WS_MLI);
    const float* ASC = (const float*)(ws + WS_ASC); const float* MLS = (const float*)(ws + WS_MLS); const float* MLN = (const float*)(ws + WS_MLN);
    constexpr size_t N_HG = 16 * 4096, N_MLC = 16 * 2048, N_MLN = 16 * 16;
    for (size_t e0 = gt; e0 < N_HG + N_MLC + N_MLN; e0 += GT) {
        if (e0 < N_HG) { const int bh = (int)(e0 >> 12), e4 = (int)(e0 & 4095); const int d = 16 * ((e4 >> 6) & 7) + 4 * ((e4 & 63) >> 4);
            f32x4 run = {0.f, 0.f, 0.f, 0.f};
            for (int s0 = 0; s0 < NSC; s0 += 16) { f32x4 loc[16], av[16];
#pragma unroll
                for (int k = 0; k < 16; ++k) { const size_t uid = (size_t)bh * NSC + s0 + k; loc[k] = __builtin_nontemporal_load((const f32x4*)(HGS + uid * 16384 + 4 * e4)); av[k] = *(const f32x4*)(ASC + uid * 128 + d); }
#pragma unroll
                for (int k = 0; k < 16; ++k) { const size_t uid = (size_t)bh * NSC + s0 + k; *(f32x4*)(HGI + uid * 16384 + 4 * e4) = run; run = av[k] * run + loc[k]; } }
        } else { const size_t e1 = e0 - N_HG; const bool isn = e1 >= N_MLC; const int bh = isn ? (int)((e1 - N_MLC) >> 4) : (int)(e1 >> 11), e4 = isn ? (int)((e1 - N_MLC) & 15) : (int)(e1 & 2047);
            f32x4 run = {0.f, 0.f, 0.f, 0.f}; float m = 0.f;
            for (int s0 = 0; s0 < NSC; s0 += 16) { f32x4 loc[16]; float Gv[16], mlv[16];
#pragma unroll
                for (int k = 0; k < 16; ++k) { const size_t uid = (size_t)bh * NSC + s0 + k; Gv[k] = MLS[uid * 4]; mlv[k] = MLS[uid * 4 + 1];
                    loc[k] = isn ? *(const f32x4*)(MLN + uid * 64 + 4 * e4) : __builtin_nontemporal_load((const f32x4*)(MLSt + uid * 8192 + 4 * e4)); }
#pragma unroll
                for (int k = 0; k < 16; ++k) { const size_t uid = (size_t)bh * NSC + s0 + k;
                    if (isn) *(f32x4*)(MLNI + uid * 64 + 4 * e4) = run; else *(f32x4*)(MLCI + uid * 8192 + 4 * e4) = run;
                    if (!isn && e4 == 0) MLI[uid] = m;
                    const float mn = fmaxf(m + Gv[k], mlv[k]); run = run * __expf(m + Gv[k] - mn) + loc[k] * __expf(mlv[k] - mn); m = mn; } }
        }
    }
}
}

__global__ void __launch_bounds__(NWAVES * 64, 2) hymba_fwd(Args args) {
    extern __shared__ __attribute__((aligned(16))) unsigned char lds[];
    Frame F;
    F.lds = (LAS unsigned char*)lds;
    F.tid = threadIdx.x; F.lane = F.tid & 63; F.wave = __builtin_amdgcn_readfirstlane(F.tid >> 6);
    F.G = gridDim.x; { const int bx = blockIdx.x; F.vcu = (F.G % 8 == 0) ? (bx % 8) * (F.G / 8) + bx / 8 : bx; }
    unsigned char* ws = args.ws;
    volatile LAS unsigned* MISC = (volatile LAS unsigned*)(F.lds + MISC_OFF);
    for (int u = F.tid; u < (LDS_BYTES - LDSCTL_OFF) / 4; u += NWAVES * 64) ((LAS unsigned*)(F.lds + LDSCTL_OFF))[u] = 0u;
    __syncthreads();
    XcdBarrier bar; bar.bar = (unsigned*)(ws + WS_CTL) + CW_BAR; bar.x = 0; bar.st = nullptr;
    if (N_LAUNCHES == 1) bar = xcd_barrier_post((unsigned*)(ws + WS_CTL) + CW_BAR, MISC + 8);
    const int lo = args.ph_lo, hi = args.ph_hi;
#ifndef PH_MASK
#define PH_MASK 0x1ff
#endif
#define IN(k) (((PH_MASK >> (k)) & 1) && lo <= (k) && (k) < hi)
#define BOTH(k) (IN(k) && IN((k) + 1))
#define GRID_BAR() do { if (N_LAUNCHES == 1) xcd_barrier(bar); } while (0)

    if (IN(0)) { p0_prologue(F, args); if (BOTH(0)) GRID_BAR(); }
    if (IN(1)) {
        pg8::Gemm g{(const bf16*)(ws + WS_XB), (const bf16*)(ws + WS_WIN), M, NIN, D}; pg8::StaticOrder S; S.init(M, NIN, F.G, (int)blockIdx.x);
        EpiInProj E{(bf16*)(ws + WS_U), (bf16*)(ws + WS_LOGF), (float*)(ws + WS_ER), (float*)(ws + WS_EL), args.in[3], (const float*)(ws + WS_OML)};
        pg8::gemm_phase<EpiInProj, pg8::StaticOrder, PG8_ALIGN, PG8_SP2>(F.lds + RING_OFF, g, S, E);
        if (BOTH(1)) GRID_BAR();
    }
    if (IN(2)) { mx::mixer_pass<false>(F, args); if (BOTH(2)) GRID_BAR(); }
    if (IN(3)) { mx::scan_pass(F, args);
        if (BOTH(3)) GRID_BAR(); }
    if (IN(4)) { mx::mixer_pass<true>(F, args);
        if (BOTH(4)) GRID_BAR(); }
    if (IN(5)) {
        pg8::Gemm g{(const bf16*)args.out, (const bf16*)(ws + WS_WOUT), M, D, D}; pg8::StaticOrder S; S.init(M, D, F.G, (int)blockIdx.x);
        EpiOutProj E{(const bf16*)(ws + WS_XB), (bf16*)(ws + WS_LOGF), (float*)(ws + WS_CTL + ((args.flags & 1) ? 768 * 1024 : CTL_ST1))};
        pg8::gemm_phase<EpiOutProj, pg8::StaticOrder, PG8_ALIGN, PG8_SP2>(F.lds + RING_OFF, g, S, E);
        if (BOTH(5)) GRID_BAR();
    }
    if (IN(6)) {
        pg8::Gemm g{(const bf16*)(ws + WS_LOGF), (const bf16*)(ws + WS_WGU), M, NGU, D}; pg8::StaticOrder S; S.init(M, NGU, F.G, (int)blockIdx.x);
        EpiGateUp E{(bf16*)(ws + WS_U), (const float*)(ws + WS_CTL + CTL_ST1), (const float*)(ws + WS_CTL + CTL_CS_GU), (const float*)(ws + WS_CTL + CTL_BW_GU)};
        pg8::gemm_phase<EpiGateUp, pg8::StaticOrder, PG8_ALIGN, PG8_SP2>(F.lds + RING_OFF, g, S, E);
        if (BOTH(6)) GRID_BAR();
    }
    if (IN(7)) {
        pg8::Gemm g{(const bf16*)(ws + WS_U), (const bf16*)(ws + WS_WDN), M, D, FF}; pg8::StaticOrder S; S.init(M, D, F.G, (int)blockIdx.x);
        EpiDown E{(bf16*)(ws + WS_LOGF), (const float*)(ws + WS_CTL + CTL_ST1), (float*)(ws + WS_CTL + CTL_ST2), args.in[10], args.in[11]};
        pg8::gemm_phase<EpiDown, pg8::StaticOrder, PG8_ALIGN, PG8_SP2>(F.lds + RING_OFF, g, S, E);
    }
    if (IN(8)) {
#ifndef NO_PGEMM
        {   int kp = PLE; asm volatile("" : "+s"(kp));
            pg8::Gemm g{(const bf16*)(ws + WS_PB), (const bf16*)(ws + WS_WPP), M, D, kp}; pg8::StaticOrder S; S.init(M, D, F.G, (int)blockIdx.x);
            EpiPleP E{(pg8::u32x4*)(ws + WS_XB)};
            pg8::gemm_phase<EpiPleP, pg8::StaticOrder, PG8_ALIGN, PG8_SP2>(F.lds + RING_OFF, g, S, E); }
#endif
        VM_WAIT(); __syncthreads();
        if (BOTH(7)) GRID_BAR();
#ifndef NO_FGEMM
        {   pg8::Gemm g{(const bf16*)(ws + WS_LOGF), (const bf16*)(ws + WS_WPG), M, D, D}; pg8::StaticOrder S; S.init(M, D, F.G, (int)blockIdx.x);
            EpiFinal E{args.out, (const bf16*)(ws + WS_LOGF), (const pg8::u32x4*)(ws + WS_XB), (const float*)(ws + WS_CTL + CTL_ST2), args.in[15], args.in[16], (const float*)(ws + WS_CTL + CTL_CS_PG), (const float*)(ws + WS_CTL + CTL_BW_PG), args.in[19]};
            pg8::gemm_phase<EpiFinal, pg8::StaticOrder, PG8_ALIGN, PG8_SP2>(F.lds + RING_OFF, g, S, E); }
#endif
    }
#undef IN
#undef BOTH
#undef GRID_BAR
}

extern "C" void kernel_launch(void* const* d_in, const int* in_sizes, int n_in, void* d_out, int out_size, void* d_ws, size_t ws_size, hipStream_t stream) {
    static int grid = 0;
    if (grid == 0) {
        if (n_in != 20 || in_sizes[0] != M * D || out_size != M * D || ws_size < WS_END) { fprintf(stderr, "kernel_launch: unexpected shapes: n_in %d in0 %d out %d ws %zu (need %zu)\n", n_in, n_in > 0 ? in_sizes[0] : -1, out_size, ws_size, (size_t)WS_END); grid = -1; return; }
        int dev = 0, cus = 0, per_cu = 0;
        if (hipGetDevice(&dev) != hipSuccess || hipDeviceGetAttribute(&cus, hipDeviceAttributeMultiprocessorCount, dev) != hipSuccess) { grid = -1; return; }
        if (hipFuncSetAttribute((const void*)hymba_fwd, hipFuncAttributeMaxDynamicSharedMemorySize, LDS_BYTES) != hipSuccess) { fprintf(stderr, "kernel_launch: hipFuncSetAttribute failed\n"); grid = -1; return; }
        if (hipOccupancyMaxActiveBlocksPerMultiprocessor(&per_cu, (const void*)hymba_fwd, NWAVES * 64, LDS_BYTES) != hipSuccess || per_cu < 1)
            fprintf(stderr, "kernel_launch: note: occupancy query reports %d workgroups per CU\n", per_cu);
        (void)hipGetLastError();
        grid = cus;
    }
    if (grid < 0) return;
    if (hipMemsetAsync((char*)d_ws + WS_CTL, 0, CTL_ZERO_BYTES, stream) != hipSuccess) { fprintf(stderr, "kernel_launch: memset failed\n"); return; }
    Args a{};
    for (int i = 0; i < 20; ++i) a.in[i] = (const float*)d_in[i];
    a.out = (float*)d_out; a.ws = (unsigned char*)d_ws;
    if (N_LAUNCHES == 1) { a.ph_lo = 0; a.ph_hi = NPHASE; hipLaunchKernelGGL(hymba_fwd, dim3(grid), dim3(NWAVES * 64), LDS_BYTES, stream, a); }
    else for (int li = 0; li < NPHASE; ++li) { a.ph_lo = li; a.ph_hi = li + 1;
#ifdef PROBE_PHASE
        if (li == PROBE_PHASE) { a.flags = 1; hipLaunchKernelGGL(hymba_fwd, dim3(grid), dim3(NWAVES * 64), LDS_BYTES, stream, a); a.flags = 0; }
#endif
        hipLaunchKernelGGL(hymba_fwd, dim3(grid), dim3(NWAVES * 64), LDS_BYTES, stream, a); }
}
```

Before: 1.110 ms.

## Prefetch epilogue column/row vectors into LDS during last K-step and pipeline residual loads

The GEMM epilogues now read their per-column vectors (bias, LN gamma/beta, colsum/weight vectors) and per-row LN statistics from LDS. Selected waves fill that LDS area with async global_load_lds during the final K iteration of each tile, instead of each thread issuing scattered global loads after the MMA loop. The prologue copies the LN, gate and bias parameters into the control area so the prefetch uses uniform workspace offsets. The out-proj and down epilogues also software-pipeline their residual row loads one to three rows ahead. The costs are extra LDS use past the ring buffer, more live registers, and a possible race if the prefetched LDS data is not synchronised before the epilogue reads it.

```diff
diff --git a/kernel.hip b/kernel.hip
--- a/kernel.hip
+++ b/kernel.hip
@@ -101,6 +101,7 @@
             const char* a2 = last ? nA : cA + (size_t)(t + 2) * kstep; const char* b2 = last ? nB : cB + (size_t)(t + 2) * kstep;
             const char* a3 = a2 + kstep; const char* b3 = b2 + kstep;
             if (last && has_next) S.a_ready(nxt);
+            if constexpr (Epi::PREFETCH) { if (last) E.prefetch(cur, wid, lane); }
             if constexpr (SP2) {
             PG8_LDB(B0, 0, 0); PG8_LDB(B1, 0, 1); PG8_SCHED; PG8_LDA(At, 0, 0); PG8_STAGE(PG8_SA(1, 1), a1 + hstep, voffA);
             PG8_WAIT_V(8); PG8_WAIT_L(0); PG8_BAR; PG8_MMA(0, 0, At, B0); PG8_MMA(0, 1, At, B1); PG8_BAR; PG8_SCHED;
@@ -183,6 +184,7 @@
 constexpr int CW_BAR = 4096;
 constexpr size_t CTL_CS_GU = 64 * 1024, CTL_BW_GU = CTL_CS_GU + NGU * 4, CTL_CS_PG = CTL_BW_GU + NGU * 4, CTL_BW_PG = CTL_CS_PG + D * 4;
 static_assert(CTL_BW_PG + D * 4 <= 128 * 1024, "ctl vectors");
+constexpr size_t CTL_G1 = 128 * 1024, CTL_B1 = CTL_G1 + D * 4, CTL_G2 = CTL_B1 + D * 4, CTL_B2 = CTL_G2 + D * 4, CTL_BG = CTL_B2 + D * 4, CTL_BIAS = 160 * 1024;
 constexpr size_t CTL_ST1 = 256 * 1024, CTL_ST2 = 512 * 1024;
 static_assert(CTL_ST2 + (size_t)M * 8 <= CTL_ZERO_BYTES, "ctl stats");
 constexpr size_t WS_OML = 1 * MiB;
@@ -212,6 +214,7 @@
 
 constexpr int RING_OFF = 0, RING_BYTES = 131072;
 constexpr int LDS_BYTES = 163840;
+constexpr int COLV_OFF = RING_OFF + RING_BYTES;
 constexpr int LDSCTL_OFF = LDS_BYTES - 1024, MISC_OFF = LDSCTL_OFF + 320;
 
 #define GAS __attribute__((address_space(1)))
@@ -302,18 +305,24 @@
 using pg8::Unit; using pg8::cvt_pk_bf16; using pg8::HALF; using pg8::BM;
 #define HF_DPP(x, ctrl) __builtin_bit_cast(float, __builtin_amdgcn_update_dpp(0, __builtin_bit_cast(int, (x)), (ctrl), 0xF, 0xF, true))
 struct EpiInProj {
-    static constexpr bool PERM = true;
-    bf16* U; bf16* EQ; float* ER; float* EL; const float* bias; const float* oml;
+    static constexpr bool PERM = true, PREFETCH = true;
+    unsigned char* ws; LAS unsigned char* pre;
+    __device__ __forceinline__ void prefetch(const Unit& u, int wid, int lane) const {
+        if (wid < 2) { const int pn = u.pn; const float* src; const float* bias = (const float*)(ws + WS_CTL + CTL_BIAS); const float* oml = (const float*)(ws + WS_OML);
+            if (wid == 0) src = (pn < 4) ? bias + ((lane < 32) ? (C_HQ + 128 * pn + 4 * lane) : (C_HF + 128 * pn + 4 * (lane - 32))) : bias + 256 * pn + 4 * lane;
+            else src = oml + 128 * (pn & 3) + 4 * (lane & 31);
+            __builtin_amdgcn_global_load_lds((const unsigned*)src, (LAS unsigned*)(pre + wid * 1024), 16, 0, 0); }
+    }
     __device__ __forceinline__ void operator()(const f32x4 (&acc)[2][2][4][2], const Unit& u, int wr, int wc, int fr, int fq) const {
         const int row0 = u.pm * BM + wr * 64 + fr, col0 = u.pn * BM + wc * 32 + 8 * fq;
-        const int pn = u.pn;
+        const int pn = u.pn; bf16* U = (bf16*)(ws + WS_U);
         const int type = (pn < 4) ? 3 : (pn < 6) ? 0 : (pn < 8) ? 1 : (pn < 12) ? 0 : 2;
         if (type != 3) {
             f32x4 bv[2][2];
 #pragma unroll
             for (int bj = 0; bj < 2; ++bj)
 #pragma unroll
-                for (int n = 0; n < 2; ++n) bv[bj][n] = *(const f32x4*)(bias + col0 + bj * HALF + 4 * n);
+                for (int n = 0; n < 2; ++n) bv[bj][n] = *(const LAS f32x4*)((const LAS float*)pre + wc * 32 + 8 * fq + bj * HALF + 4 * n);
             const size_t tbase = (pn < 6) ? UO_V : (pn < 8) ? UO_G : (pn == 8) ? UO_MQ : (pn == 9) ? UO_MK : (pn < 12) ? UO_MV : UO_MO;
             const bool narrow = (pn == 8) || (pn == 9);
             const int hpair = narrow ? 0 : 2 * (pn & 1);
@@ -339,19 +348,21 @@
                         *(pg8::u32x4*)(dst[bj] + row * W) = w; } }
         } else {
             const int ch = wc * 32 + 8 * fq;
+            f32x4 bvv[2], ovv[2], bqv[2];
+#pragma unroll
+            for (int n = 0; n < 2; ++n) { const LAS float* P = (const LAS float*)pre + ch + 4 * n; bqv[n] = *(const LAS f32x4*)P; bvv[n] = *(const LAS f32x4*)(P + 128); ovv[n] = *(const LAS f32x4*)(P + 256); }
 #pragma unroll
             for (int ai = 0; ai < 2; ++ai) { const int cidx = u.pm * 4 + ai * 2 + wr;
 #pragma unroll
                 for (int n = 0; n < 2; ++n) { const size_t hoff = ((size_t)pn * M + (size_t)(row0 + ai * HALF)) * 128 + ch + 4 * n;
                     hf_block(acc[ai][1][0][n], acc[ai][1][1][n], acc[ai][1][2][n], acc[ai][1][3][n], acc[ai][0][0][n], acc[ai][0][1][n], acc[ai][0][2][n], acc[ai][0][3][n],
-                             pn * 128 + ch + 4 * n, (bf16*)((char*)U + UO_Q) + hoff, (bf16*)((char*)U + UO_K) + hoff, cidx, fr); } }
+                             bvv[n], ovv[n], bqv[n], pn * 128 + ch + 4 * n, (bf16*)((char*)U + UO_Q) + hoff, (bf16*)((char*)U + UO_K) + hoff, cidx, fr); } }
         }
     }
     static __device__ __forceinline__ float hf_total(float scanv) {
         float o = scanv - HF_DPP(scanv, 0x111);
         o += HF_DPP(o, 0x128); o += HF_DPP(o, 0x124); o += HF_DPP(o, 0x122); o += HF_DPP(o, 0x121); return o; }
-    __device__ __forceinline__ void hf_block(const f32x4& a0, const f32x4& a1, const f32x4& a2, const f32x4& a3, const f32x4& q0, const f32x4& q1, const f32x4& q2, const f32x4& q3, int c, bf16* uqp, bf16* ukp, int cidx, int fr) const {
-        const f32x4 bv = *(const f32x4*)(bias + C_HF + c), ov = *(const f32x4*)(oml + c), bq = *(const f32x4*)(bias + C_HQ + c);
+    __device__ __forceinline__ void hf_block(const f32x4& a0, const f32x4& a1, const f32x4& a2, const f32x4& a3, const f32x4& q0, const f32x4& q1, const f32x4& q2, const f32x4& q3, const f32x4& bv, const f32x4& ov, const f32x4& bq, int c, bf16* uqp, bf16* ukp, int cidx, int fr) const {
         f32x4 k0, k1, k2, k3, l0, l1, l2, l3;
 #define HF_SCAN { x += HF_DPP(x, 0x111); x += HF_DPP(x, 0x112); x += HF_DPP(x, 0x114); x += HF_DPP(x, 0x118); }
 #define HF_BC(v) hf_total(v)
@@ -369,28 +380,33 @@
             *(pg8::u32x2*)(uqp + (size_t)(M) * 16 * 128) = we; *(pg8::u32x2*)(ukp + (size_t)(M) * 16 * 128) = wk; }
         HF_ST(b0, k0, q0, 0) __builtin_amdgcn_sched_barrier(0); HF_ST(b1, k1, q1, 1) __builtin_amdgcn_sched_barrier(0); HF_ST(b2, k2, q2, 2) __builtin_amdgcn_sched_barrier(0); HF_ST(b3, k3, q3, 3) __builtin_amdgcn_sched_barrier(0);
 #undef HF_ST
-        if (fr == 0) { f32x4 er, el;
+        if (fr == 0) { f32x4 er, el; float* ER = (float*)(ws + WS_ER); float* EL = (float*)(ws + WS_EL);
 #pragma unroll
             for (int j = 0; j < 4; ++j) { er[j] = __expf(r[j]); el[j] = __expf(bl[j] - r[j]); }
             *(f32x4*)(ER + (size_t)cidx * 512 + c) = er; *(f32x4*)(EL + (size_t)cidx * 512 + c) = el; }
     }
 };
 struct EpiOutProj {
-    static constexpr bool PERM = true;
-    const bf16* X; bf16* YB; float* ST;
+    static constexpr bool PERM = true, PREFETCH = false;
+    unsigned char* ws; unsigned stoff;
     __device__ __forceinline__ void operator()(const f32x4 (&acc)[2][2][4][2], const Unit& u, int wr, int wc, int fr, int fq) const {
         const int row0 = u.pm * BM + wr * 64 + fr, col0 = u.pn * BM + wc * 32 + 8 * fq;
+        const bf16* X = (const bf16*)(ws + WS_XB); bf16* YB = (bf16*)(ws + WS_LOGF); float* ST = (float*)(ws + WS_CTL + stoff);
+        pg8::u32x4 xw[4][2];
+#pragma unroll
+        for (int m = 0; m < 4; ++m)
+#pragma unroll
+            for (int bj = 0; bj < 2; ++bj) xw[m][bj] = __builtin_nontemporal_load((const pg8::u32x4*)(X + (size_t)(row0 + m * 16) * D + col0 + bj * HALF));
 #pragma unroll
         for (int ai = 0; ai < 2; ++ai) {
-            pg8::u32x4 xw[4][2];
-#pragma unroll
-            for (int m = 0; m < 4; ++m)
-#pragma unroll
-                for (int bj = 0; bj < 2; ++bj) xw[m][bj] = __builtin_nontemporal_load((const pg8::u32x4*)(X + (size_t)(row0 + ai * HALF + m * 16) * D + col0 + bj * HALF));
 #pragma unroll
             for (int m = 0; m < 4; ++m) { const size_t row = (size_t)(row0 + ai * HALF + m * 16); const size_t off = row * D + col0; float s = 0.f, q = 0.f;
-#pragma unroll
-                for (int bj = 0; bj < 2; ++bj) { const pg8::u32x4 x = xw[m][bj];
+                const pg8::u32x4 xc[2] = {xw[m][0], xw[m][1]};
+                if (ai == 0) {
+#pragma unroll
+                    for (int bj = 0; bj < 2; ++bj) xw[m][bj] = __builtin_nontemporal_load((const pg8::u32x4*)(X + (size_t)(row0 + HALF + m * 16) * D + col0 + bj * HALF)); }
+#pragma unroll
+                for (int bj = 0; bj < 2; ++bj) { const pg8::u32x4 x = xc[bj];
                     const f32x4 x0 = {bflo(x.x), bfhi(x.x), bflo(x.y), bfhi(x.y)}, x1 = {bflo(x.z), bfhi(x.z), bflo(x.w), bfhi(x.w)};
                     const f32x4 v0 = x0 * ALPHA + acc[ai][bj][m][0], v1 = x1 * ALPHA + acc[ai][bj][m][1];
                     pg8::u32x4 w; w.x = cvt_pk_bf16(v0[0], v0[1]); w.y = cvt_pk_bf16(v0[2], v0[3]); w.z = cvt_pk_bf16(v1[0], v1[1]); w.w = cvt_pk_bf16(v1[2], v1[3]);
@@ -398,24 +414,35 @@
                     s += (v0[0] + v0[1]) + (v0[2] + v0[3]) + (v1[0] + v1[1]) + (v1[2] + v1[3]);
                     q += (v0[0] * v0[0] + v0[1] * v0[1]) + (v0[2] * v0[2] + v0[3] * v0[3]) + (v1[0] * v1[0] + v1[1] * v1[1]) + (v1[2] * v1[2] + v1[3] * v1[3]); }
                 s += __shfl_xor(s, 16); s += __shfl_xor(s, 32); q += __shfl_xor(q, 16); q += __shfl_xor(q, 32);
-                if (fq == 0) { atomicAdd(ST + 2 * row, s); atomicAdd(ST + 2 * row + 1, q); } }
-            asm volatile("" ::: "memory"); }
+                if (fq == 0) { atomicAdd(ST + 2 * row, s); atomicAdd(ST + 2 * row + 1, q); }
+                asm volatile("" ::: "memory"); } }
     }
 };
 struct EpiGateUp {
-    static constexpr bool PERM = true;
-    bf16* H; const float* ST; const float* cs; const float* bw;
+    static constexpr bool PERM = true, PREFETCH = true;
+    unsigned char* ws; LAS unsigned char* pre;
+    __device__ __forceinline__ void prefetch(const Unit& u, int wid, int lane) const {
+        if (wid < 4) { const float* ST = (const float*)(ws + WS_CTL + CTL_ST1); const float* cs = (const float*)(ws + WS_CTL + CTL_CS_GU); const float* bw = (const float*)(ws + WS_CTL + CTL_BW_GU);
+            const float* src = (wid < 2) ? ST + 2 * (size_t)(u.pm * BM + 128 * wid) + 4 * lane : ((wid == 2) ? cs : bw) + u.pn * BM + 4 * lane;
+            __builtin_amdgcn_global_load_lds((const unsigned*)src, (LAS unsigned*)(pre + wid * 1024), 16, 0, 0); }
+    }
     __device__ __forceinline__ void operator()(const f32x4 (&acc)[2][2][4][2], const Unit& u, int wr, int wc, int fr, int fq) const {
-        const int row0 = u.pm * BM + wr * 64 + fr, cw = wc * 32 + 8 * fq;
-        const int bcol = u.pn * BM + cw;
+        const int rl = wr * 64 + fr, row0 = u.pm * BM + rl, cw = wc * 32 + 8 * fq;
+        const LAS float* P = (const LAS float*)pre; bf16* H = (bf16*)(ws + WS_U);
         f32x4 cg[2], cu[2], bg[2], bu[2];
 #pragma unroll
-        for (int n = 0; n < 2; ++n) { cg[n] = *(const f32x4*)(cs + bcol + 4 * n); cu[n] = *(const f32x4*)(cs + bcol + HALF + 4 * n); bg[n] = *(const f32x4*)(bw + bcol + 4 * n); bu[n] = *(const f32x4*)(bw + bcol + HALF + 4 * n); }
+        for (int n = 0; n < 2; ++n) { cg[n] = *(const LAS f32x4*)(P + 512 + cw + 4 * n); cu[n] = *(const LAS f32x4*)(P + 512 + HALF + cw + 4 * n); bg[n] = *(const LAS f32x4*)(P + 768 + cw + 4 * n); bu[n] = *(const LAS f32x4*)(P + 768 + HALF + cw + 4 * n); }
+        float mua[2][4], rra[2][4];
 #pragma unroll
         for (int ai = 0; ai < 2; ++ai)
 #pragma unroll
+            for (int m = 0; m < 4; ++m) { const f32x2 st = *(const LAS f32x2*)(P + 2 * (rl + ai * HALF + m * 16));
+                const float mean = st.x * (1.0f / D), var = st.y * (1.0f / D) - mean * mean; mua[ai][m] = mean; rra[ai][m] = __builtin_amdgcn_rsqf(fmaxf(var, 0.f) + LN_EPS); }
+#pragma unroll
+        for (int ai = 0; ai < 2; ++ai)
+#pragma unroll
             for (int m = 0; m < 4; ++m) { const size_t row = (size_t)(row0 + ai * HALF + m * 16);
-                const f32x2 st = *(const f32x2*)(ST + 2 * row); const float mu = st.x * (1.0f / D), var = st.y * (1.0f / D) - mu * mu, r = rsqrtf(fmaxf(var, 0.f) + LN_EPS);
+                const float mu = mua[ai][m], r = rra[ai][m];
                 f32x4 hv[2];
 #pragma unroll
                 for (int n = 0; n < 2; ++n) {
@@ -426,27 +453,38 @@
     }
 };
 struct EpiDown {
-    static constexpr bool PERM = true;
-    bf16* YB; const float* ST1; float* ST2; const float* g1; const float* b1;
+    static constexpr bool PERM = true, PREFETCH = true;
+    unsigned char* ws; LAS unsigned char* pre;
+    __device__ __forceinline__ void prefetch(const Unit& u, int wid, int lane) const {
+        if (wid < 4) { const float* ST1 = (const float*)(ws + WS_CTL + CTL_ST1); const float* g1 = (const float*)(ws + WS_CTL + CTL_G1); const float* b1 = (const float*)(ws + WS_CTL + CTL_B1);
+            const float* src = (wid < 2) ? ST1 + 2 * (size_t)(u.pm * BM + 128 * wid) + 4 * lane : ((wid == 2) ? g1 : b1) + u.pn * BM + 4 * lane;
+            __builtin_amdgcn_global_load_lds((const unsigned*)src, (LAS unsigned*)(pre + wid * 1024), 16, 0, 0); }
+    }
     __device__ __forceinline__ void operator()(const f32x4 (&acc)[2][2][4][2], const Unit& u, int wr, int wc, int fr, int fq) const {
         const int row0 = u.pm * BM + wr * 64 + fr, col0 = u.pn * BM + wc * 32 + 8 * fq;
+        bf16* YB = (bf16*)(ws + WS_LOGF); float* ST2 = (float*)(ws + WS_CTL + CTL_ST2);
         f32x4 gv[2][2], bv[2][2];
 #pragma unroll
         for (int bj = 0; bj < 2; ++bj)
 #pragma unroll
-            for (int n = 0; n < 2; ++n) { gv[bj][n] = *(const f32x4*)(g1 + col0 + bj * HALF + 4 * n); bv[bj][n] = *(const f32x4*)(b1 + col0 + bj * HALF + 4 * n); }
+            for (int n = 0; n < 2; ++n) { const LAS float* P = (const LAS float*)pre + 512 + wc * 32 + 8 * fq + bj * HALF + 4 * n; gv[bj][n] = *(const LAS f32x4*)P; bv[bj][n] = *(const LAS f32x4*)(P + 256); }
+        pg8::u32x4 yw[3][2];
+#pragma unroll
+        for (int m = 0; m < 3; ++m)
+#pragma unroll
+            for (int bj = 0; bj < 2; ++bj) yw[m][bj] = *(const pg8::u32x4*)(YB + (size_t)(row0 + m * 16) * D + col0 + bj * HALF);
 #pragma unroll
         for (int ai = 0; ai < 2; ++ai) {
-            pg8::u32x4 yw[4][2]; f32x2 st[4];
-#pragma unroll
-            for (int m = 0; m < 4; ++m) { const size_t row = (size_t)(row0 + ai * HALF + m * 16); st[m] = *(const f32x2*)(ST1 + 2 * row);
-#pragma unroll
-                for (int bj = 0; bj < 2; ++bj) yw[m][bj] = *(const pg8::u32x4*)(YB + row * D + col0 + bj * HALF); }
-#pragma unroll
-            for (int m = 0; m < 4; ++m) { const size_t row = (size_t)(row0 + ai * HALF + m * 16); const size_t off = row * D + col0; float s = 0.f, q = 0.f;
-                const float mu = st[m].x * (1.0f / D), var = st[m].y * (1.0f / D) - mu * mu, r = rsqrtf(fmaxf(var, 0.f) + LN_EPS);
-#pragma unroll
-                for (int bj = 0; bj < 2; ++bj) { const pg8::u32x4 y = yw[m][bj];
+#pragma unroll
+            for (int m = 0; m < 4; ++m) { const size_t row = (size_t)(row0 + ai * HALF + m * 16); const size_t off = row * D + col0; float s = 0.f, q = 0.f; const int ri = ai * 4 + m, sl = ri % 3;
+                const f32x2 st = *(const LAS f32x2*)((const LAS float*)pre + 2 * (wr * 64 + fr + ai * HALF + m * 16));
+                const float mu = st.x * (1.0f / D), var = st.y * (1.0f / D) - mu * mu, r = __builtin_amdgcn_rsqf(fmaxf(var, 0.f) + LN_EPS);
+                const pg8::u32x4 yc[2] = {yw[sl][0], yw[sl][1]};
+                if (ri + 3 < 8) { const int na = (ri + 3) >> 2, nm = (ri + 3) & 3;
+#pragma unroll
+                    for (int bj = 0; bj < 2; ++bj) yw[sl][bj] = *(const pg8::u32x4*)(YB + (size_t)(row0 + na * HALF + nm * 16) * D + col0 + bj * HALF); }
+#pragma unroll
+                for (int bj = 0; bj < 2; ++bj) { const pg8::u32x4 y = yc[bj];
                     const f32x4 y0 = {bflo(y.x), bfhi(y.x), bflo(y.y), bfhi(y.y)}, y1 = {bflo(y.z), bfhi(y.z), bflo(y.w), bfhi(y.w)};
                     const f32x4 x0 = (y0 - mu) * r * gv[bj][0] + bv[bj][0], x1 = (y1 - mu) * r * gv[bj][1] + bv[bj][1];
                     const f32x4 v0 = x0 * ALPHA + acc[ai][bj][m][0], v1 = x1 * ALPHA + acc[ai][bj][m][1];
@@ -455,15 +493,15 @@
                     s += (v0[0] + v0[1]) + (v0[2] + v0[3]) + (v1[0] + v1[1]) + (v1[2] + v1[3]);
                     q += (v0[0] * v0[0] + v0[1] * v0[1]) + (v0[2] * v0[2] + v0[3] * v0[3]) + (v1[0] * v1[0] + v1[1] * v1[1]) + (v1[2] * v1[2] + v1[3] * v1[3]); }
                 s += __shfl_xor(s, 16); s += __shfl_xor(s, 32); q += __shfl_xor(q, 16); q += __shfl_xor(q, 32);
-                if (fq == 0) { atomicAdd(ST2 + 2 * row, s); atomicAdd(ST2 + 2 * row + 1, q); } }
-            asm volatile("" ::: "memory"); }
+                if (fq == 0) { atomicAdd(ST2 + 2 * row, s); atomicAdd(ST2 + 2 * row + 1, q); }
+                asm volatile("" ::: "memory"); } }
     }
 };
 struct EpiPleP {
-    static constexpr bool PERM = true;
-    pg8::u32x4* SCR;
+    static constexpr bool PERM = true, PREFETCH = false;
+    unsigned char* ws;
     __device__ __forceinline__ void operator()(const f32x4 (&acc)[2][2][4][2], const Unit& u, int wr, int wc, int fr, int fq) const {
-        pg8::u32x4* slab = SCR + (size_t)(u.pm * 4 + u.pn) * 8192 + threadIdx.x;
+        pg8::u32x4* slab = (pg8::u32x4*)(ws + WS_XB) + (size_t)(u.pm * 4 + u.pn) * 8192 + threadIdx.x;
 #pragma unroll
         for (int ai = 0; ai < 2; ++ai)
 #pragma unroll
@@ -475,22 +513,29 @@
     }
 };
 struct EpiFinal {
-    static constexpr bool PERM = true;
-    float* OUT; const bf16* YB; const pg8::u32x4* SCR; const float* ST2; const float* g2; const float* b2; const float* cs; const float* bw; const float* bgate;
+    static constexpr bool PERM = true, PREFETCH = true;
+    float* OUT; unsigned char* ws; LAS unsigned char* pre;
+    __device__ __forceinline__ void prefetch(const Unit& u, int wid, int lane) const {
+        if (wid < 7) { const size_t vo = (wid == 2) ? CTL_G2 : (wid == 3) ? CTL_B2 : (wid == 4) ? CTL_CS_PG : (wid == 5) ? CTL_BW_PG : CTL_BG;
+            const float* src = (wid < 2) ? (const float*)(ws + WS_CTL + CTL_ST2) + 2 * (size_t)(u.pm * BM + 128 * wid) + 4 * lane : (const float*)(ws + WS_CTL + vo) + u.pn * BM + 4 * lane;
+            __builtin_amdgcn_global_load_lds((const unsigned*)src, (LAS unsigned*)(pre + wid * 1024), 16, 0, 0); }
+    }
     __device__ __forceinline__ void operator()(const f32x4 (&acc)[2][2][4][2], const Unit& u, int wr, int wc, int fr, int fq) const {
         const int row0 = u.pm * BM + wr * 64 + fr, col0 = u.pn * BM + wc * 32 + 8 * fq;
-        const pg8::u32x4* slab = SCR + (size_t)(u.pm * 4 + u.pn) * 8192 + threadIdx.x;
+        const bf16* YB = (const bf16*)(ws + WS_LOGF);
+        const pg8::u32x4* slab = (const pg8::u32x4*)(ws + WS_XB) + (size_t)(u.pm * 4 + u.pn) * 8192 + threadIdx.x;
         float mu[2][4], rr[2][4];
 #pragma unroll
         for (int ai = 0; ai < 2; ++ai)
 #pragma unroll
             for (int m = 0; m < 4; ++m) { const size_t row = (size_t)(row0 + ai * HALF + m * 16);
-                const f32x2 st = *(const f32x2*)(ST2 + 2 * row); const float mean = st.x * (1.0f / D), var = st.y * (1.0f / D) - mean * mean; mu[ai][m] = mean; rr[ai][m] = rsqrtf(fmaxf(var, 0.f) + LN_EPS); }
+                const f32x2 st = *(const LAS f32x2*)((const LAS float*)pre + 2 * (wr * 64 + fr + ai * HALF + m * 16)); const float mean = st.x * (1.0f / D), var = st.y * (1.0f / D) - mean * mean; mu[ai][m] = mean; rr[ai][m] = __builtin_amdgcn_rsqf(fmaxf(var, 0.f) + LN_EPS); }
 #pragma unroll
         for (int bj = 0; bj < 2; ++bj) { const int c = col0 + bj * HALF;
             f32x4 gv[2], bv[2], cv[2], wv[2];
 #pragma unroll
-            for (int n = 0; n < 2; ++n) { gv[n] = *(const f32x4*)(g2 + c + 4 * n); bv[n] = *(const f32x4*)(b2 + c + 4 * n); cv[n] = *(const f32x4*)(cs + c + 4 * n); wv[n] = *(const f32x4*)(bw + c + 4 * n) + *(const f32x4*)(bgate + c + 4 * n); }
+            for (int n = 0; n < 2; ++n) { const LAS float* P = (const LAS float*)pre + 512 + wc * 32 + 8 * fq + bj * HALF + 4 * n;
+                gv[n] = *(const LAS f32x4*)P; bv[n] = *(const LAS f32x4*)(P + 256); cv[n] = *(const LAS f32x4*)(P + 512); wv[n] = *(const LAS f32x4*)(P + 768) + *(const LAS f32x4*)(P + 1024); }
 #pragma unroll
             for (int ai = 0; ai < 2; ++ai) {
 #pragma unroll
@@ -563,6 +608,9 @@
         if (r < I_PG) { p0_transpose_item<0>(wpg, D, D, D / 32, (bf16*)(ws + WS_WPG), ln2_g, ln2_b, cs_pg, bw_pg, scr, r, F.lane); continue; } r -= I_PG;
         p0_transpose_item<0>(wpp, PLE, D, D / 32, (bf16*)(ws + WS_WPP), nullptr, nullptr, nullptr, nullptr, scr, r, F.lane);
     }
+    if (gw >= 1 && gw <= 6) { const int v = gw - 1; const float* src = (v == 0) ? ln1_g : (v == 1) ? ln1_b : (v == 2) ? ln2_g : (v == 3) ? ln2_b : (v == 4) ? a.in[19] : a.in[3];
+        float* dst = (float*)(ws + WS_CTL + ((v == 0) ? CTL_G1 : (v == 1) ? CTL_B1 : (v == 2) ? CTL_G2 : (v == 3) ? CTL_B2 : (v == 4) ? CTL_BG : CTL_BIAS)); const int len = (v == 5) ? PROJW : D;
+        for (int c = 4 * F.lane; c < len; c += 256) *(f32x4*)(dst + c) = *(const f32x4*)(src + c); }
     if (gw == 0) { const float* lg = a.in[4]; float* oml = (float*)(ws + WS_OML);
         for (int c = F.lane; c < 512; c += 64) { const float l0 = lg[c], l1 = lg[512 + c]; const float mx = fmaxf(l0, l1); const float e0 = __expf(l0 - mx), e1 = __expf(l1 - mx); oml[c] = e1 / (e0 + e1); } }
     {
@@ -1003,7 +1051,7 @@
     if (IN(0)) { p0_prologue(F, args); if (BOTH(0)) GRID_BAR(); }
     if (IN(1)) {
         pg8::Gemm g{(const bf16*)(ws + WS_XB), (const bf16*)(ws + WS_WIN), M, NIN, D}; pg8::StaticOrder S; S.init(M, NIN, F.G, (int)blockIdx.x);
-        EpiInProj E{(bf16*)(ws + WS_U), (bf16*)(ws + WS_LOGF), (float*)(ws + WS_ER), (float*)(ws + WS_EL), args.in[3], (const float*)(ws + WS_OML)};
+        EpiInProj E{ws, F.lds + COLV_OFF};
         pg8::gemm_phase<EpiInProj, pg8::StaticOrder, PG8_ALIGN, PG8_SP2>(F.lds + RING_OFF, g, S, E);
         if (BOTH(1)) GRID_BAR();
     }
@@ -1014,33 +1062,33 @@
         if (BOTH(4)) GRID_BAR(); }
     if (IN(5)) {
         pg8::Gemm g{(const bf16*)args.out, (const bf16*)(ws + WS_WOUT), M, D, D}; pg8::StaticOrder S; S.init(M, D, F.G, (int)blockIdx.x);
-        EpiOutProj E{(const bf16*)(ws + WS_XB), (bf16*)(ws + WS_LOGF), (float*)(ws + WS_CTL + ((args.flags & 1) ? 768 * 1024 : CTL_ST1))};
+        EpiOutProj E{ws, (args.flags & 1) ? 768u * 1024u : (unsigned)CTL_ST1};
         pg8::gemm_phase<EpiOutProj, pg8::StaticOrder, PG8_ALIGN, PG8_SP2>(F.lds + RING_OFF, g, S, E);
         if (BOTH(5)) GRID_BAR();
     }
     if (IN(6)) {
         pg8::Gemm g{(const bf16*)(ws + WS_LOGF), (const bf16*)(ws + WS_WGU), M, NGU, D}; pg8::StaticOrder S; S.init(M, NGU, F.G, (int)blockIdx.x);
-        EpiGateUp E{(bf16*)(ws + WS_U), (const float*)(ws + WS_CTL + CTL_ST1), (const float*)(ws + WS_CTL + CTL_CS_GU), (const float*)(ws + WS_CTL + CTL_BW_GU)};
+        EpiGateUp E{ws, F.lds + COLV_OFF};
         pg8::gemm_phase<EpiGateUp, pg8::StaticOrder, PG8_ALIGN, PG8_SP2>(F.lds + RING_OFF, g, S, E);
         if (BOTH(6)) GRID_BAR();
     }
     if (IN(7)) {
         pg8::Gemm g{(const bf16*)(ws + WS_U), (const bf16*)(ws + WS_WDN), M, D, FF}; pg8::StaticOrder S; S.init(M, D, F.G, (int)blockIdx.x);
-        EpiDown E{(bf16*)(ws + WS_LOGF), (const float*)(ws + WS_CTL + CTL_ST1), (float*)(ws + WS_CTL + CTL_ST2), args.in[10], args.in[11]};
+        EpiDown E{ws, F.lds + COLV_OFF};
         pg8::gemm_phase<EpiDown, pg8::StaticOrder, PG8_ALIGN, PG8_SP2>(F.lds + RING_OFF, g, S, E);
     }
     if (IN(8)) {
 #ifndef NO_PGEMM
         {   int kp = PLE; asm volatile("" : "+s"(kp));
             pg8::Gemm g{(const bf16*)(ws + WS_PB), (const bf16*)(ws + WS_WPP), M, D, kp}; pg8::StaticOrder S; S.init(M, D, F.G, (int)blockIdx.x);
-            EpiPleP E{(pg8::u32x4*)(ws + WS_XB)};
+            EpiPleP E{ws};
             pg8::gemm_phase<EpiPleP, pg8::StaticOrder, PG8_ALIGN, PG8_SP2>(F.lds + RING_OFF, g, S, E); }
 #endif
         VM_WAIT(); __syncthreads();
         if (BOTH(7)) GRID_BAR();
 #ifndef NO_FGEMM
         {   pg8::Gemm g{(const bf16*)(ws + WS_LOGF), (const bf16*)(ws + WS_WPG), M, D, D}; pg8::StaticOrder S; S.init(M, D, F.G, (int)blockIdx.x);
-            EpiFinal E{args.out, (const bf16*)(ws + WS_LOGF), (const pg8::u32x4*)(ws + WS_XB), (const float*)(ws + WS_CTL + CTL_ST2), args.in[15], args.in[16], (const float*)(ws + WS_CTL + CTL_CS_PG), (const float*)(ws + WS_CTL + CTL_BW_PG), args.in[19]};
+            EpiFinal E{args.out, ws, F.lds + COLV_OFF};
             pg8::gemm_phase<EpiFinal, pg8::StaticOrder, PG8_ALIGN, PG8_SP2>(F.lds + RING_OFF, g, S, E); }
 #endif
     }
```

After: 1.091 ms. Within noise of the previous version (-1.7%).
